# Optimization experiments

Hardware: AMD Instinct MI355X
Metric: run time of the kernel (lower is better)

The kernel has to match this reference:

```python
"""One inference step of a 2-layer hybrid decoder trunk (HGRN2 / mLSTM interleaved, squared-ReLU MLP).

Layer i uses token mixer (i mod 2): even layers = HGRN2 gated linear recurrence with state expansion,
odd layers = xLSTM mLSTM matrix memory. Every layer: x += mixer(rmsnorm(x)); x += mlp(rmsnorm(x)).
A final RMSNorm is applied. Two request groups share all weights:
  prompt: x_prompt (BATCH, SEQ, D_MODEL), starts from zero recurrent state.
  sample: x_sample (DEC_BATCH, DEC_SEQ, D_MODEL), continues from carried recurrent state.
Inputs (state):
  state_hgrn_S  (N_A, DEC_BATCH, HGRN_HEADS, HGRN_DK, HGRN_DV)   HGRN2 matrix state
  state_mlstm_C (N_B, DEC_BATCH, MLSTM_HEADS, MLSTM_DK, MLSTM_DV) stabilised mLSTM matrix memory
  state_mlstm_n (N_B, DEC_BATCH, MLSTM_HEADS, MLSTM_DK)           stabilised normaliser
  state_mlstm_m (N_B, DEC_BATCH, MLSTM_HEADS)                     running-max stabiliser
Returns the tuple
  (y_prompt (BATCH, SEQ, D_MODEL), y_sample (DEC_BATCH, DEC_SEQ, D_MODEL),
   S_prompt (N_A, BATCH, ...), C_prompt (N_B, BATCH, ...), n_prompt (N_B, BATCH, ...), m_prompt (N_B, BATCH, H),
   S_sample (N_A, DEC_BATCH, ...), C_sample, n_sample, m_sample)  -- same layouts as the state inputs.
"""
import math
import jax, jax.numpy as jnp
from jax import lax

D_MODEL = 1024
BATCH = 8
SEQ = 2048
DEPTH = 2
DEC_BATCH = 128
DEC_SEQ = 8

N_MIXERS = 2
N_A = (DEPTH + 1) // 2
N_B = DEPTH // 2
HGRN_HEADS = 8
HGRN_DK = 128
HGRN_DV = D_MODEL // HGRN_HEADS
MLSTM_HEADS = 8
MLSTM_DV = D_MODEL // MLSTM_HEADS
MLSTM_DK = MLSTM_DV // 2
D_FF = 4 * D_MODEL
CHUNK = 64
GATE_SOFTCAP = 15.0
EPS = 1e-6


F32 = jnp.float32


def rmsnorm(x, w):
    x32 = x.astype(F32)
    y = x32 * lax.rsqrt(jnp.mean(x32 * x32, axis=-1, keepdims=True) + EPS)
    return (y * w.astype(F32)).astype(x.dtype)


def head_rmsnorm(o, w):
    H, d = o.shape[-2], o.shape[-1]
    return o * lax.rsqrt(jnp.mean(o * o, axis=-1, keepdims=True) + EPS) * w.astype(F32).reshape(H, d)


def softcap(x, cap):
    return cap * jnp.tanh(x / cap)


def _to_chunks(a, L):
    B, T, H, d = a.shape
    return a.reshape(B, T // L, L, H, d).transpose(1, 0, 3, 2, 4)


def _from_chunks(a):
    NC, B, H, L, d = a.shape
    return a.transpose(1, 0, 3, 2, 4).reshape(B, NC * L, H, d)


def hgrn2_recurrence(q, k, v, log_f, S0):
    """S_t = diag(f_t) S_{t-1} + k_t v_t^T (k_t = 1 - f_t), o_t = S_t^T q_t, chunkwise with exact per-token causality.
    q, k, log_f: (B, T, H, DK); v: (B, T, H, DV); S0: (B, H, DK, DV). All float32."""
    T = q.shape[1]
    L = math.gcd(T, CHUNK)
    causal = jnp.tril(jnp.ones((L, L), dtype=bool))

    def step(S, inp):
        qc, kc, vc, fc = inp
        b = jnp.cumsum(fc, axis=2)
        diff = b[:, :, :, None, :] - b[:, :, None, :, :]
        decay = jnp.exp(jnp.where(causal[:, :, None], diff, -jnp.inf))
        A = jnp.einsum('bhtd,bhsd,bhtsd->bhts', qc, kc, decay)
        o = jnp.einsum('bhts,bhsv->bhtv', A, vc) + jnp.einsum('bhtd,bhdv->bhtv', qc * jnp.exp(b), S)
        bL = b[:, :, -1:, :]
        S_new = jnp.exp(bL[:, :, 0, :, None]) * S + jnp.einsum('bhsd,bhsv->bhdv', kc * jnp.exp(bL - b), vc)
        return S_new, o

    S_T, o = lax.scan(step, S0, (_to_chunks(q, L), _to_chunks(k, L), _to_chunks(v, L), _to_chunks(log_f, L)))
    return _from_chunks(o), S_T


def hgrn2_mixer(h, S0, w_in, lb, out_norm_w, w_out):
    B, T, _ = h.shape
    hk = HGRN_HEADS * HGRN_DK
    hv = HGRN_HEADS * HGRN_DV
    proj = h @ w_in
    q, f, i, g = jnp.split(proj, [hk, 2 * hk, 2 * hk + hv], axis=-1)
    forget = lb + (1.0 - lb) * jax.nn.sigmoid(f.astype(F32))
    log_f = jnp.log(forget)
    k = 1.0 - forget
    shp = lambda a, d: a.reshape(B, T, HGRN_HEADS, d)
    o, S_T = hgrn2_recurrence(shp(jax.nn.silu(q.astype(F32)), HGRN_DK), shp(k, HGRN_DK),
                              shp(i.astype(F32), HGRN_DV), shp(log_f, HGRN_DK), S0.astype(F32))
    o = head_rmsnorm(o, out_norm_w) * shp(jax.nn.silu(g.astype(F32)), HGRN_DV)
    out = o.reshape(B, T, hv).astype(h.dtype) @ w_out
    return out, S_T.astype(S0.dtype)


def mlstm_recurrence(q, k, v, log_i, log_f, C0, n0, m0):
    """Stabilised mLSTM, chunkwise-parallel, identical to the per-token recurrence
    m_t = max(logf_t + m_{t-1}, logi_t), C_t = e^{logf_t+m_{t-1}-m_t} C_{t-1} + e^{logi_t-m_t} k_t v_t^T, n likewise,
    h_t = (q_t C_t) / max(|q_t . n_t|, e^{-m_t}).
    q, k: (B, T, H, DK); v: (B, T, H, DV); log_i, log_f: (B, T, H)."""
    T = q.shape[1]
    L = math.gcd(T, CHUNK)
    causal = jnp.tril(jnp.ones((L, L), dtype=bool))

    def step(carry, inp):
        C, n, m = carry
        qc, kc, vc, ic, fc = inp
        ic = ic[..., 0]
        fc = fc[..., 0]
        b = jnp.cumsum(fc, axis=-1)
        logw = jnp.where(causal, b[..., :, None] - b[..., None, :] + ic[..., None, :], -jnp.inf)
        inter = b + m[..., None]
        m_t = jnp.maximum(inter, jnp.max(logw, axis=-1))
        w_intra = jnp.exp(logw - m_t[..., None])
        w_inter = jnp.exp(inter - m_t)
        s = jnp.einsum('bhtd,bhsd->bhts', qc, kc) * w_intra
        num = jnp.einsum('bhts,bhsv->bhtv', s, vc) + w_inter[..., None] * jnp.einsum('bhtd,bhdv->bhtv', qc, C)
        den = jnp.sum(s, axis=-1) + w_inter * jnp.einsum('bhtd,bhd->bht', qc, n)
        h = num / jnp.maximum(jnp.abs(den), jnp.exp(-m_t))[..., None]
        bL = b[..., -1]
        g = bL[..., None] - b + ic
        m_new = jnp.maximum(bL + m, jnp.max(g, axis=-1))
        ws = jnp.exp(g - m_new[..., None])
        wc = jnp.exp(bL + m - m_new)
        C_new = wc[..., None, None] * C + jnp.einsum('bhs,bhsd,bhsv->bhdv', ws, kc, vc)
        n_new = wc[..., None] * n + jnp.einsum('bhs,bhsd->bhd', ws, kc)
        return (C_new, n_new, m_new), h

    (C_T, n_T, m_T), h = lax.scan(
        step, (C0, n0, m0),
        (_to_chunks(q, L), _to_chunks(k, L), _to_chunks(v, L),
         _to_chunks(log_i[..., None], L), _to_chunks(log_f[..., None], L)))
    return _from_chunks(h), C_T, n_T, m_T


def mlstm_mixer(h, C0, n0, m0, w_in, gate_bias, out_norm_w, w_out):
    B, T, _ = h.shape
    H = MLSTM_HEADS
    qk = H * MLSTM_DK
    hv = H * MLSTM_DV
    proj = (h @ w_in).astype(F32)
    q, k, v, o, gi, gf = jnp.split(proj, [qk, 2 * qk, 2 * qk + hv, 2 * qk + 2 * hv, 2 * qk + 2 * hv + H], axis=-1)
    gb = gate_bias.astype(F32)
    log_i = softcap(gi + gb[:H], GATE_SOFTCAP)
    log_f = jax.nn.log_sigmoid(softcap(gf + gb[H:], GATE_SOFTCAP))
    q = q * (MLSTM_DK ** -0.5)
    hh, C_T, n_T, m_T = mlstm_recurrence(
        q.reshape(B, T, H, MLSTM_DK), k.reshape(B, T, H, MLSTM_DK), v.reshape(B, T, H, MLSTM_DV),
        log_i, log_f, C0.astype(F32), n0.astype(F32), m0.astype(F32))
    hh = head_rmsnorm(hh, out_norm_w) * jax.nn.sigmoid(o).reshape(B, T, H, MLSTM_DV)
    out = hh.reshape(B, T, hv).astype(h.dtype) @ w_out
    return out, C_T.astype(C0.dtype), n_T.astype(n0.dtype), m_T.astype(m0.dtype)


def sqrelu_mlp(x, w_up, w_down):
    return jnp.square(jax.nn.relu(x @ w_up)) @ w_down


def trunk(x, S_in, C_in, n_in, m_in, norm_mixer_w, norm_ffn_w, hgrn_w_in, hgrn_lower_bound_logits,
          hgrn_out_norm_w, hgrn_w_out, mlstm_w_in, mlstm_gate_bias, mlstm_out_norm_w, mlstm_w_out,
          ffn_w_up, ffn_w_down, final_norm_w):
    lower_bounds = jnp.cumsum(jax.nn.softmax(hgrn_lower_bound_logits.astype(F32), axis=0), axis=0)
    S_out, C_out, n_out, m_out = [], [], [], []
    for layer in range(DEPTH):
        hn = rmsnorm(x, norm_mixer_w[layer])
        j = layer // N_MIXERS
        if layer % N_MIXERS == 0:
            out, S = hgrn2_mixer(hn, S_in[j], hgrn_w_in[j], lower_bounds[layer], hgrn_out_norm_w[j], hgrn_w_out[j])
            S_out.append(S)
        else:
            out, C, n, m = mlstm_mixer(hn, C_in[j], n_in[j], m_in[j], mlstm_w_in[j], mlstm_gate_bias[j],
                                       mlstm_out_norm_w[j], mlstm_w_out[j])
            C_out.append(C)
            n_out.append(n)
            m_out.append(m)
        x = x + out
        x = x + sqrelu_mlp(rmsnorm(x, norm_ffn_w[layer]), ffn_w_up[layer], ffn_w_down[layer])
    y = rmsnorm(x, final_norm_w)
    return y, jnp.stack(S_out), jnp.stack(C_out), jnp.stack(n_out), jnp.stack(m_out)


def setup_inputs(seed: int = 0) -> dict:
    key = jax.random.key(seed)
    ks = jax.random.split(key, 24)
    nrm = lambda k, shape, s: jax.random.normal(k, shape, F32) * s
    hk = HGRN_HEADS * HGRN_DK
    hv = HGRN_HEADS * HGRN_DV
    qk = MLSTM_HEADS * MLSTM_DK
    mv = MLSTM_HEADS * MLSTM_DV
    H = MLSTM_HEADS
    gate_bias = jnp.concatenate([
        nrm(ks[10], (N_B, H), 0.1),
        3.0 + 3.0 * jax.random.uniform(ks[11], (N_B, H), F32)], axis=-1)
    return {
        "x_prompt": nrm(ks[0], (BATCH, SEQ, D_MODEL), 1.0),
        "x_sample": nrm(ks[1], (DEC_BATCH, DEC_SEQ, D_MODEL), 1.0),
        "state_hgrn_S": nrm(ks[2], (N_A, DEC_BATCH, HGRN_HEADS, HGRN_DK, HGRN_DV), 0.5),
        "state_mlstm_C": nrm(ks[3], (N_B, DEC_BATCH, MLSTM_HEADS, MLSTM_DK, MLSTM_DV), 0.3),
        "state_mlstm_n": nrm(ks[4], (N_B, DEC_BATCH, MLSTM_HEADS, MLSTM_DK), 0.3),
        "state_mlstm_m": jax.random.uniform(ks[5], (N_B, DEC_BATCH, MLSTM_HEADS), F32, -2.0, 2.0),
        "norm_mixer_w": 1.0 + nrm(ks[6], (DEPTH, D_MODEL), 0.02),
        "norm_ffn_w": 1.0 + nrm(ks[7], (DEPTH, D_MODEL), 0.02),
        "hgrn_w_in": nrm(ks[8], (N_A, D_MODEL, 2 * hk + 2 * hv), D_MODEL ** -0.5),
        "hgrn_lower_bound_logits": nrm(ks[9], (DEPTH + 1, hk), 0.1),
        "hgrn_out_norm_w": 1.0 + nrm(ks[12], (N_A, hv), 0.02),
        "hgrn_w_out": nrm(ks[13], (N_A, hv, D_MODEL), hv ** -0.5),
        "mlstm_w_in": nrm(ks[14], (N_B, D_MODEL, 2 * qk + 2 * mv + 2 * H), D_MODEL ** -0.5),
        "mlstm_gate_bias": gate_bias,
        "mlstm_out_norm_w": 1.0 + nrm(ks[15], (N_B, mv), 0.02),
        "mlstm_w_out": nrm(ks[16], (N_B, mv, D_MODEL), mv ** -0.5),
        "ffn_w_up": nrm(ks[17], (DEPTH, D_MODEL, D_FF), D_MODEL ** -0.5),
        "ffn_w_down": nrm(ks[18], (DEPTH, D_FF, D_MODEL), D_FF ** -0.5),
        "final_norm_w": 1.0 + nrm(ks[19], (D_MODEL,), 0.02),
    }


def reference(x_prompt, x_sample, state_hgrn_S, state_mlstm_C, state_mlstm_n, state_mlstm_m,
              norm_mixer_w, norm_ffn_w, hgrn_w_in, hgrn_lower_bound_logits, hgrn_out_norm_w, hgrn_w_out,
              mlstm_w_in, mlstm_gate_bias, mlstm_out_norm_w, mlstm_w_out, ffn_w_up, ffn_w_down, final_norm_w):
    Bp = x_prompt.shape[0]
    S0 = jnp.zeros((N_A, Bp) + state_hgrn_S.shape[2:], state_hgrn_S.dtype)
    C0 = jnp.zeros((N_B, Bp) + state_mlstm_C.shape[2:], state_mlstm_C.dtype)
    n0 = jnp.zeros((N_B, Bp) + state_mlstm_n.shape[2:], state_mlstm_n.dtype)
    m0 = jnp.zeros((N_B, Bp) + state_mlstm_m.shape[2:], state_mlstm_m.dtype)
    y_prompt, S_p, C_p, n_p, m_p = trunk(
        x_prompt, S0, C0, n0, m0, norm_mixer_w, norm_ffn_w, hgrn_w_in, hgrn_lower_bound_logits,
        hgrn_out_norm_w, hgrn_w_out, mlstm_w_in, mlstm_gate_bias, mlstm_out_norm_w, mlstm_w_out,
        ffn_w_up, ffn_w_down, final_norm_w)
    y_sample, S_s, C_s, n_s, m_s = trunk(
        x_sample, state_hgrn_S, state_mlstm_C, state_mlstm_n, state_mlstm_m, norm_mixer_w, norm_ffn_w,
        hgrn_w_in, hgrn_lower_bound_logits, hgrn_out_norm_w, hgrn_w_out, mlstm_w_in, mlstm_gate_bias,
        mlstm_out_norm_w, mlstm_w_out, ffn_w_up, ffn_w_down, final_norm_w)
    return (y_prompt, y_sample, S_p, C_p, n_p, m_p, S_s, C_s, n_s, m_s)
```

## Files before the change

### kernel.hip

```cpp
#include <hip/hip_runtime.h>
#include <cstdio>
#include <cstdint>
#include <cmath>
namespace pg8 {
#define PG8_LAS __attribute__((address_space(3)))
typedef unsigned short bf16_t;
typedef short bf16x8 __attribute__((ext_vector_type(8)));
typedef float f32x4 __attribute__((ext_vector_type(4)));
typedef unsigned u32x4 __attribute__((ext_vector_type(4)));
constexpr int BM = 256, BK = 64, HALF = 128, HTB = HALF * BK * 2  , STAGE_BYTES = 8 * HTB, NXCD = 8, WGM = 8;

__host__ __device__ __forceinline__ int lds_byte(int r, int c) { const int st = (r >> 4) * 2 + (c >> 5), rr = r & 15, cc = c & 31, ob = rr * 64 + cc * 2; return st * 1024 + (ob ^ (((ob >> 9) & 1) << 5)); }
__host__ __device__ __forceinline__ void stage_rc(int b, int& R, int& C) { const int st = b / 1024, sb = b % 1024, swz = sb ^ (((sb >> 9) & 1) << 5); R = (st >> 1) * 16 + swz / 64; C = (st & 1) * 32 + (swz % 64) / 2; }
__host__ __device__ __forceinline__ int perm32(int rho) { const int n = rho >> 4, i = rho & 15; return 8 * (i >> 2) + 4 * n + (i & 3); }

struct Unit { int pm, pn; };
struct Gemm { const bf16_t* A; const bf16_t* Bt; int M, N, K; };

struct StaticOrder {
    int nM, nN, nwg, G, c;
    __host__ __device__ void init(int M, int N, int G_, int c_) { nM = M / BM; nN = N / BM; nwg = nM * nN; G = G_; c = c_; }
    __host__ __device__ bool next(int i, Unit& u) const {
        const long L = (long)i * G + c; if (L >= nwg) return false;
        int wgid = (int)L; { const int q = nwg / NXCD, r = nwg % NXCD, xcd = wgid % NXCD, off = wgid / NXCD; wgid = (xcd < r ? xcd * (q + 1) : r * (q + 1) + (xcd - r) * q) + off; }
        const int nig = WGM * nN, gid = wgid / nig, fm = gid * WGM, gsz = (nM - fm) < WGM ? (nM - fm) : WGM;
        u.pm = fm + ((wgid % nig) % gsz); u.pn = (wgid % nig) / gsz; return true;
    }
    __device__ __forceinline__ void a_ready(const Unit&) const {}
    __device__ __forceinline__ void done(const Unit&) const {}
};

typedef unsigned u32x2 __attribute__((ext_vector_type(2)));
__device__ __forceinline__ unsigned f2bf_(float f) { unsigned u = __builtin_bit_cast(unsigned, f); return (u + 0x7fffu + ((u >> 16) & 1u)) >> 16; }
typedef float f32x2c_ __attribute__((ext_vector_type(2))); typedef __bf16 bf16x2c_ __attribute__((ext_vector_type(2)));
__device__ __forceinline__ unsigned pkbf(float lo, float hi) { f32x2c_ v = {lo, hi}; bf16x2c_ b = __builtin_convertvector(v, bf16x2c_); return __builtin_bit_cast(unsigned, b); }
__device__ __forceinline__ unsigned pkh(float lo, float hi) { const _Float16 a = (_Float16)lo, b = (_Float16)hi; return (unsigned)__builtin_bit_cast(unsigned short, a) | ((unsigned)__builtin_bit_cast(unsigned short, b) << 16); }
__device__ __forceinline__ float sigm(float x) { return __builtin_amdgcn_rcpf(1.0f + __expf(-x)); }
constexpr float NORM_EPS = 1e-6f;
constexpr int XROW0 = 16384;

struct EpiHgrnIn {
    static constexpr bool PERM = true, AFTER_DRAIN = false;
    bf16_t* Q; bf16_t* LF; bf16_t* V; bf16_t* G; const float* ss; const float* lb;
    template <int GRP> __device__ __forceinline__ void run(const f32x4 (&acc)[2][2][4][2], const Unit& u, int wr, int wc, int fr, int fq) const {
        const int row0 = u.pm * BM + wr * 64 + fr, gc0 = (u.pn & 3) * BM + wc * 32 + 8 * fq;
        bf16_t* dst = GRP == 0 ? Q : GRP == 1 ? LF : GRP == 2 ? V : G;
        f32x4 lbv[2][2];
        if (GRP == 1) {
#pragma unroll
            for (int bj = 0; bj < 2; ++bj)
#pragma unroll
                for (int n = 0; n < 2; ++n) lbv[bj][n] = *(const f32x4*)(lb + gc0 + bj * HALF + 4 * n);
        }
#pragma unroll
        for (int ai = 0; ai < 2; ++ai)
#pragma unroll
            for (int m = 0; m < 4; ++m) { const int row = row0 + ai * HALF + m * 16; const float rs = rsqrtf(ss[row] * (1.0f / 1024.0f) + NORM_EPS);
                bf16_t* rowp = dst + (size_t)row * 1024 + gc0;
#pragma unroll
                for (int bj = 0; bj < 2; ++bj) { float x[8];
#pragma unroll
                    for (int n = 0; n < 2; ++n)
#pragma unroll
                        for (int j = 0; j < 4; ++j) x[4 * n + j] = acc[ai][bj][m][n][j] * rs;
                    u32x4 w;
                    if (GRP == 0 || GRP == 3) {
#pragma unroll
                        for (int j = 0; j < 8; ++j) x[j] = x[j] * sigm(x[j]);
                    }
                    if (GRP == 1) {
#pragma unroll
                        for (int j = 0; j < 8; ++j) { const float l = lbv[bj][j >> 2][j & 3]; x[j] = __logf(l + (1.0f - l) * sigm(x[j])); }
                        w.x = pkh(x[0], x[1]); w.y = pkh(x[2], x[3]); w.z = pkh(x[4], x[5]); w.w = pkh(x[6], x[7]);
                    } else { w.x = pkbf(x[0], x[1]); w.y = pkbf(x[2], x[3]); w.z = pkbf(x[4], x[5]); w.w = pkbf(x[6], x[7]); }
                    *(u32x4*)(rowp + bj * HALF) = w; } }
    }
    __device__ __forceinline__ void operator()(const f32x4 (&acc)[2][2][4][2], const Unit& u, int wr, int wc, int fr, int fq) const {
        const int grp = u.pn >> 2;
        if (grp == 0) run<0>(acc, u, wr, wc, fr, fq); else if (grp == 1) run<1>(acc, u, wr, wc, fr, fq); else if (grp == 2) run<2>(acc, u, wr, wc, fr, fq); else run<3>(acc, u, wr, wc, fr, fq);
    }
    __device__ __forceinline__ void extra(const f32x4 (&accE)[2], const Unit& u, int wr, int wc, int fr, int fq) const {
        const int grp = u.pn >> 2, row = XROW0 + 16 * u.pm + fr, gc0 = (u.pn & 3) * BM + wr * HALF + wc * 32 + 8 * fq;
        const float rs = rsqrtf(ss[row] * (1.0f / 1024.0f) + NORM_EPS);
        float x[8];
#pragma unroll
        for (int j = 0; j < 8; ++j) x[j] = accE[j >> 2][j & 3] * rs;
        bf16_t* dst = grp == 0 ? Q : grp == 1 ? LF : grp == 2 ? V : G;
        u32x4 w;
        if (grp == 0 || grp == 3) {
#pragma unroll
            for (int j = 0; j < 8; ++j) x[j] = x[j] * sigm(x[j]);
        }
        if (grp == 1) {
#pragma unroll
            for (int j = 0; j < 8; ++j) { const float l = lb[gc0 + j]; x[j] = __logf(l + (1.0f - l) * sigm(x[j])); }
            w.x = pkh(x[0], x[1]); w.y = pkh(x[2], x[3]); w.z = pkh(x[4], x[5]); w.w = pkh(x[6], x[7]);
        } else { w.x = pkbf(x[0], x[1]); w.y = pkbf(x[2], x[3]); w.z = pkbf(x[4], x[5]); w.w = pkbf(x[6], x[7]); }
        *(u32x4*)(dst + (size_t)row * 1024 + gc0) = w;
    }
};

struct EpiMlstmIn {
    static constexpr bool PERM = true, AFTER_DRAIN = false;
    bf16_t* Qm; bf16_t* Km; bf16_t* Vm; bf16_t* Om; float* GT; const float* ss; const float* gb;
    template <int GRP> __device__ __forceinline__ void run(const f32x4 (&acc)[2][2][4][2], const Unit& u, int wr, int wc, int fr, int fq) const {
        const int row0 = u.pm * BM + wr * 64 + fr;
        const int ld = GRP < 2 ? 512 : 1024;
        const int tb = GRP == 0 ? 0 : GRP == 1 ? 2 : GRP == 2 ? 4 : 8;
        const int gc0 = (u.pn - tb) * BM + wc * 32 + 8 * fq;
        bf16_t* dst = GRP == 0 ? Qm : GRP == 1 ? Km : GRP == 2 ? Vm : Om;
#pragma unroll
        for (int ai = 0; ai < 2; ++ai)
#pragma unroll
            for (int m = 0; m < 4; ++m) { const int row = row0 + ai * HALF + m * 16; const float rs = rsqrtf(ss[row] * (1.0f / 1024.0f) + NORM_EPS);
                bf16_t* rowp = dst + (size_t)row * ld + gc0;
#pragma unroll
                for (int bj = 0; bj < 2; ++bj) { float x[8];
#pragma unroll
                    for (int n = 0; n < 2; ++n)
#pragma unroll
                        for (int j = 0; j < 4; ++j) x[4 * n + j] = acc[ai][bj][m][n][j] * rs;
                    if (GRP == 0) {
#pragma unroll
                        for (int j = 0; j < 8; ++j) x[j] *= 0.125f;
                    }
                    if (GRP == 3) {
#pragma unroll
                        for (int j = 0; j < 8; ++j) x[j] = sigm(x[j]);
                    }
                    u32x4 w; w.x = pkbf(x[0], x[1]); w.y = pkbf(x[2], x[3]); w.z = pkbf(x[4], x[5]); w.w = pkbf(x[6], x[7]);
                    *(u32x4*)(rowp + bj * HALF) = w; } }
    }
    __device__ __forceinline__ void gates(const f32x4 (&acc)[2][2][4][2], const Unit& u, int wr, int wc, int fr, int fq) const {
        if (wc != 0 || fq >= 2) return;
        const int row0 = u.pm * BM + wr * 64 + fr;
#pragma unroll
        for (int ai = 0; ai < 2; ++ai)
#pragma unroll
            for (int m = 0; m < 4; ++m) { const int row = row0 + ai * HALF + m * 16; const float rs = rsqrtf(ss[row] * (1.0f / 1024.0f) + NORM_EPS);
                float x[8];
#pragma unroll
                for (int n = 0; n < 2; ++n)
#pragma unroll
                    for (int j = 0; j < 4; ++j) x[4 * n + j] = acc[ai][0][m][n][j] * rs;
#pragma unroll
                for (int j = 0; j < 8; ++j) { const float y2 = (x[j] + gb[8 * fq + j]) * (2.0f / 15.0f); const float z = 15.0f - 30.0f * __builtin_amdgcn_rcpf(__expf(y2) + 1.0f); x[j] = fq == 0 ? z : -__logf(1.0f + __expf(-z)); }
                float* o = GT + (size_t)row * 16 + 8 * fq;
                *(f32x4*)o = (f32x4){x[0], x[1], x[2], x[3]}; *(f32x4*)(o + 4) = (f32x4){x[4], x[5], x[6], x[7]}; }
    }
    __device__ __forceinline__ void operator()(const f32x4 (&acc)[2][2][4][2], const Unit& u, int wr, int wc, int fr, int fq) const {
        const int pn = u.pn;
        if (pn < 2) run<0>(acc, u, wr, wc, fr, fq); else if (pn < 4) run<1>(acc, u, wr, wc, fr, fq); else if (pn < 8) run<2>(acc, u, wr, wc, fr, fq); else if (pn < 12) run<3>(acc, u, wr, wc, fr, fq); else gates(acc, u, wr, wc, fr, fq);
    }
    __device__ __forceinline__ void extra(const f32x4 (&accE)[2], const Unit& u, int wr, int wc, int fr, int fq) const {
        const int pn = u.pn, row = XROW0 + 16 * u.pm + fr;
        const float rs = rsqrtf(ss[row] * (1.0f / 1024.0f) + NORM_EPS);
        float x[8];
#pragma unroll
        for (int j = 0; j < 8; ++j) x[j] = accE[j >> 2][j & 3] * rs;
        if (pn == 12) {
            if (wr != 0 || wc != 0 || fq >= 2) return;
#pragma unroll
            for (int j = 0; j < 8; ++j) { const float y2 = (x[j] + gb[8 * fq + j]) * (2.0f / 15.0f); const float z = 15.0f - 30.0f * __builtin_amdgcn_rcpf(__expf(y2) + 1.0f); x[j] = fq == 0 ? z : -__logf(1.0f + __expf(-z)); }
            float* o = GT + (size_t)row * 16 + 8 * fq;
            *(f32x4*)o = (f32x4){x[0], x[1], x[2], x[3]}; *(f32x4*)(o + 4) = (f32x4){x[4], x[5], x[6], x[7]};
            return;
        }
        const int grp = pn < 2 ? 0 : pn < 4 ? 1 : pn < 8 ? 2 : 3, tb = grp == 0 ? 0 : grp == 1 ? 2 : grp == 2 ? 4 : 8, ld = grp < 2 ? 512 : 1024;
        const int gc0 = (pn - tb) * BM + wr * HALF + wc * 32 + 8 * fq;
        bf16_t* dst = grp == 0 ? Qm : grp == 1 ? Km : grp == 2 ? Vm : Om;
        if (grp == 0) {
#pragma unroll
            for (int j = 0; j < 8; ++j) x[j] *= 0.125f;
        }
        if (grp == 3) {
#pragma unroll
            for (int j = 0; j < 8; ++j) x[j] = sigm(x[j]);
        }
        u32x4 w; w.x = pkbf(x[0], x[1]); w.y = pkbf(x[2], x[3]); w.z = pkbf(x[4], x[5]); w.w = pkbf(x[6], x[7]);
        *(u32x4*)(dst + (size_t)row * ld + gc0) = w;
    }
};

struct EpiUp {
    static constexpr bool PERM = true, AFTER_DRAIN = false;
    bf16_t* U; const float* ss;
    __device__ __forceinline__ void operator()(const f32x4 (&acc)[2][2][4][2], const Unit& u, int wr, int wc, int fr, int fq) const {
        const int row0 = u.pm * BM + wr * 64 + fr, c0 = u.pn * BM + wc * 32 + 8 * fq;
#pragma unroll
        for (int ai = 0; ai < 2; ++ai)
#pragma unroll
            for (int m = 0; m < 4; ++m) { const int row = row0 + ai * HALF + m * 16; const float rs = rsqrtf(ss[row] * (1.0f / 1024.0f) + NORM_EPS);
                bf16_t* rowp = U + (size_t)row * 4096 + c0;
#pragma unroll
                for (int bj = 0; bj < 2; ++bj) { float x[8];
#pragma unroll
                    for (int n = 0; n < 2; ++n)
#pragma unroll
                        for (int j = 0; j < 4; ++j) { const float a = fmaxf(acc[ai][bj][m][n][j] * rs, 0.0f); x[4 * n + j] = a * a; }
                    u32x4 w; w.x = pkbf(x[0], x[1]); w.y = pkbf(x[2], x[3]); w.z = pkbf(x[4], x[5]); w.w = pkbf(x[6], x[7]);
                    *(u32x4*)(rowp + bj * HALF) = w; } }
    }
    __device__ __forceinline__ void extra(const f32x4 (&accE)[2], const Unit& u, int wr, int wc, int fr, int fq) const {
        const int row = XROW0 + 16 * u.pm + fr, c0 = u.pn * BM + wr * HALF + wc * 32 + 8 * fq;
        const float rs = rsqrtf(ss[row] * (1.0f / 1024.0f) + NORM_EPS);
        float x[8];
#pragma unroll
        for (int j = 0; j < 8; ++j) { const float a = fmaxf(accE[j >> 2][j & 3] * rs, 0.0f); x[j] = a * a; }
        u32x4 w; w.x = pkbf(x[0], x[1]); w.y = pkbf(x[2], x[3]); w.z = pkbf(x[4], x[5]); w.w = pkbf(x[6], x[7]);
        *(u32x4*)(U + (size_t)row * 4096 + c0) = w;
    }
};

struct EpiResid {
    static constexpr bool PERM = false, AFTER_DRAIN = false;
    const float* base0; const float* base1; float* X; bf16_t* Xb; float* ssq;
    __device__ __forceinline__ void operator()(const f32x4 (&acc)[2][2][4][2], const Unit& u, int wr, int wc, int fr, int fq) const {
        const int row0 = u.pm * BM + wr * 64 + fr, c0 = u.pn * BM + wc * 32 + 4 * fq;
        const float* bs = u.pm < 64 ? base0 : base1 - (size_t)16384 * 1024;
#pragma unroll
        for (int ai = 0; ai < 2; ++ai)
#pragma unroll
            for (int m = 0; m < 4; ++m) { const int row = row0 + ai * HALF + m * 16; const size_t off = (size_t)row * 1024 + c0; float s = 0.f;
#pragma unroll
                for (int bj = 0; bj < 2; ++bj)
#pragma unroll
                    for (int n = 0; n < 2; ++n) { const f32x4 b = *(const f32x4*)(bs + off + bj * HALF + n * 16); const f32x4 v = b + acc[ai][bj][m][n];
                        *(f32x4*)(X + off + bj * HALF + n * 16) = v; u32x2 w; w.x = pkbf(v[0], v[1]); w.y = pkbf(v[2], v[3]); *(u32x2*)(Xb + off + bj * HALF + n * 16) = w;
                        s += (v[0] * v[0] + v[1] * v[1]) + (v[2] * v[2] + v[3] * v[3]); }
                s += __shfl_xor(s, 16); s += __shfl_xor(s, 32);
                if (fq == 0) atomicAdd(ssq + row, s); }
    }
    __device__ __forceinline__ void extra(const f32x4 (&accE)[2], const Unit& u, int wr, int wc, int fr, int fq) const {
        const int row = XROW0 + 16 * u.pm + fr, c0 = u.pn * BM + wr * HALF + wc * 32 + 4 * fq;
        const float* bs = base1 - (size_t)XROW0 * 1024; const size_t off = (size_t)row * 1024 + c0; float s = 0.f;
#pragma unroll
        for (int n = 0; n < 2; ++n) { const f32x4 b = *(const f32x4*)(bs + off + n * 16); const f32x4 v = b + accE[n];
            *(f32x4*)(X + off + n * 16) = v; u32x2 w; w.x = pkbf(v[0], v[1]); w.y = pkbf(v[2], v[3]); *(u32x2*)(Xb + off + n * 16) = w;
            s += (v[0] * v[0] + v[1] * v[1]) + (v[2] * v[2] + v[3] * v[3]); }
        s += __shfl_xor(s, 16); s += __shfl_xor(s, 32);
        if (fq == 0) atomicAdd(ssq + row, s);
    }
};
template <class Epi, class Sched, bool ALIGN_EPI = false, bool SP2 = false>
__device__ __forceinline__ void gemm_phase(PG8_LAS unsigned char* lds, const Gemm g, const Sched& S, const Epi& E) {
    const int tid = threadIdx.x, wid = __builtin_amdgcn_readfirstlane(tid >> 6), lane = tid & 63, wr = wid >> 2, wc = wid & 3, fr = lane & 15, fq = lane >> 4;
    const int K = g.K, nt = K / BK;
    unsigned voffA[2], voffB[2];
#pragma unroll
    for (int i = 0; i < 2; ++i) { int R, C; stage_rc(tid * 16 + i * 8192, R, C); const int Rb = Epi::PERM ? ((R & ~31) + perm32(R & 31)) : R;
        voffA[i] = (unsigned)(R * K + C) * 2u; voffB[i] = (unsigned)(Rb * K + C) * 2u; }
    const size_t kstep = (size_t)(BK * 2);
    const size_t hstep = (size_t)HALF * K * 2;
    const size_t tstep = 2 * hstep;
    const unsigned ldsw = (unsigned)wid * 1024u;
    const int aoff = lds_byte(wr * 64 + fr, fq * 8), boff = lds_byte(wc * 32 + fr, fq * 8);
#define PG8_SA(b, h) (((b) * 2 + (h)) * HTB)
#define PG8_SB(b, h) ((4 + (b) * 2 + (h)) * HTB)
#define PG8_STAGE(bufoff, gbase, voff) do { _Pragma("unroll") for (int _i = 0; _i < 2; ++_i) \
        __builtin_amdgcn_global_load_lds((const unsigned*)((const char*)(gbase) + (voff)[_i]), (PG8_LAS unsigned*)(lds + (bufoff) + ldsw + _i * 8192), 16, 0, 0); } while (0)
#define PG8_LDA(dst, b, h) do { _Pragma("unroll") for (int m = 0; m < 4; ++m) _Pragma("unroll") for (int k = 0; k < 2; ++k) dst[m][k] = *(const PG8_LAS bf16x8*)(lds + PG8_SA(b, h) + aoff + m * 2048 + k * 1024); } while (0)
#define PG8_LDB(dst, b, h) do { _Pragma("unroll") for (int n = 0; n < 2; ++n) _Pragma("unroll") for (int k = 0; k < 2; ++k) dst[n][k] = *(const PG8_LAS bf16x8*)(lds + PG8_SB(b, h) + boff + n * 2048 + k * 1024); } while (0)
#define PG8_MMA(ai, bj, At, Bt) do { __builtin_amdgcn_s_setprio(1); _Pragma("unroll") for (int m = 0; m < 4; ++m) _Pragma("unroll") for (int n = 0; n < 2; ++n) _Pragma("unroll") for (int k = 0; k < 2; ++k) \
        acc[ai][bj][m][n] = __builtin_amdgcn_mfma_f32_16x16x32_bf16(Bt[n][k], At[m][k], acc[ai][bj][m][n], 0, 0, 0); __builtin_amdgcn_s_setprio(0); } while (0)
#define PG8_WAIT_V(n) asm volatile("s_waitcnt vmcnt(" #n ")" ::: "memory")
#define PG8_WAIT_L(n) asm volatile("s_waitcnt lgkmcnt(" #n ")" ::: "memory")
#define PG8_BAR __builtin_amdgcn_s_barrier()
#define PG8_SCHED __builtin_amdgcn_sched_barrier(0)
    Unit cur, nxt; int ui = 0;
    if (!S.next(0, cur)) return;
    f32x4 acc[2][2][4][2];
#pragma unroll
    for (int a = 0; a < 2; ++a)
#pragma unroll
        for (int b = 0; b < 2; ++b)
#pragma unroll
            for (int m = 0; m < 4; ++m)
#pragma unroll
                for (int n = 0; n < 2; ++n) acc[a][b][m][n] = (f32x4){0.f, 0.f, 0.f, 0.f};
    bf16x8 At[4][2], B0[2][2], B1[2][2];
    const char* cA = (const char*)g.A + (size_t)cur.pm * tstep; const char* cB = (const char*)g.Bt + (size_t)cur.pn * tstep;
    S.a_ready(cur);
    if constexpr (SP2) {
        PG8_STAGE(PG8_SB(0, 0), cB, voffB); PG8_STAGE(PG8_SB(0, 1), cB + hstep, voffB); PG8_STAGE(PG8_SA(0, 0), cA, voffA); PG8_STAGE(PG8_SA(0, 1), cA + hstep, voffA);
        if (wr == 1) PG8_BAR;
        PG8_WAIT_V(2); PG8_BAR;
        PG8_STAGE(PG8_SB(1, 0), cB + kstep, voffB); PG8_STAGE(PG8_SA(1, 0), cA + kstep, voffA); PG8_STAGE(PG8_SB(1, 1), cB + hstep + kstep, voffB);
        PG8_WAIT_V(6); PG8_BAR;
    } else {
        PG8_STAGE(PG8_SB(0, 0), cB, voffB); PG8_STAGE(PG8_SA(0, 0), cA, voffA); PG8_STAGE(PG8_SB(0, 1), cB + hstep, voffB); PG8_STAGE(PG8_SA(0, 1), cA + hstep, voffA);
        if (wr == 1) PG8_BAR;
        PG8_WAIT_V(4); PG8_BAR;
        PG8_STAGE(PG8_SB(1, 0), cB + kstep, voffB); PG8_STAGE(PG8_SA(1, 0), cA + kstep, voffA); PG8_STAGE(PG8_SB(1, 1), cB + hstep + kstep, voffB);
        PG8_WAIT_V(6); PG8_BAR;
    }
    for (;;) {
        const bool has_next = S.next(ui + 1, nxt);
        const char* nA = has_next ? (const char*)g.A + (size_t)nxt.pm * tstep : cA; const char* nB = has_next ? (const char*)g.Bt + (size_t)nxt.pn * tstep : cB;
        for (int t = 0; t < nt; t += 2) {
            const bool last = (t == nt - 2);
            const char* a1 = cA + (size_t)(t + 1) * kstep;
            const char* a2 = last ? nA : cA + (size_t)(t + 2) * kstep; const char* b2 = last ? nB : cB + (size_t)(t + 2) * kstep;
            const char* a3 = a2 + kstep; const char* b3 = b2 + kstep;
            if (last && has_next) S.a_ready(nxt);
            if constexpr (SP2) {
            PG8_LDB(B0, 0, 0); PG8_LDB(B1, 0, 1); PG8_SCHED; PG8_LDA(At, 0, 0); PG8_STAGE(PG8_SA(1, 1), a1 + hstep, voffA);
            PG8_WAIT_V(8); PG8_WAIT_L(0); PG8_BAR; PG8_MMA(0, 0, At, B0); PG8_MMA(0, 1, At, B1); PG8_BAR; PG8_SCHED;
            PG8_LDA(At, 0, 1); PG8_STAGE(PG8_SB(0, 0), b2, voffB); PG8_STAGE(PG8_SB(0, 1), b2 + hstep, voffB); PG8_STAGE(PG8_SA(0, 0), a2, voffA);
            PG8_WAIT_V(8); PG8_WAIT_L(0); PG8_BAR; PG8_MMA(1, 0, At, B0); PG8_MMA(1, 1, At, B1); PG8_BAR; PG8_SCHED;
            PG8_LDB(B0, 1, 0); PG8_LDB(B1, 1, 1); PG8_SCHED; PG8_LDA(At, 1, 0); PG8_STAGE(PG8_SA(0, 1), a2 + hstep, voffA);
            PG8_WAIT_V(8); PG8_WAIT_L(0); PG8_BAR; PG8_MMA(0, 0, At, B0); PG8_MMA(0, 1, At, B1); PG8_BAR; PG8_SCHED;
            PG8_LDA(At, 1, 1); PG8_STAGE(PG8_SB(1, 0), b3, voffB); PG8_STAGE(PG8_SB(1, 1), b3 + hstep, voffB); PG8_STAGE(PG8_SA(1, 0), a3, voffA);
            PG8_WAIT_V(8); PG8_WAIT_L(0); PG8_BAR; PG8_MMA(1, 0, At, B0); PG8_MMA(1, 1, At, B1); PG8_BAR; PG8_SCHED;
            } else {
            PG8_LDB(B0, 0, 0); PG8_SCHED; PG8_LDA(At, 0, 0); PG8_STAGE(PG8_SA(1, 1), a1 + hstep, voffA);
            PG8_WAIT_L(8); PG8_BAR; PG8_WAIT_L(0); PG8_MMA(0, 0, At, B0); PG8_BAR; PG8_SCHED;
            PG8_LDB(B1, 0, 1); PG8_STAGE(PG8_SB(0, 0), b2, voffB);
            PG8_BAR; PG8_WAIT_L(0); PG8_MMA(0, 1, At, B1); PG8_BAR;
            PG8_LDA(At, 0, 1); PG8_STAGE(PG8_SA(0, 0), a2, voffA);
            PG8_BAR; PG8_WAIT_L(0); PG8_MMA(1, 0, At, B0); PG8_BAR; PG8_SCHED;
            PG8_STAGE(PG8_SB(0, 1), b2 + hstep, voffB);
            PG8_WAIT_V(6); PG8_BAR; PG8_MMA(1, 1, At, B1); PG8_BAR;
            PG8_LDB(B0, 1, 0); PG8_SCHED; PG8_LDA(At, 1, 0); PG8_STAGE(PG8_SA(0, 1), a2 + hstep, voffA);
            PG8_WAIT_L(8); PG8_BAR; PG8_WAIT_L(0); PG8_MMA(0, 0, At, B0); PG8_BAR; PG8_SCHED;
            PG8_LDB(B1, 1, 1); PG8_STAGE(PG8_SB(1, 0), b3, voffB);
            PG8_BAR; PG8_WAIT_L(0); PG8_MMA(0, 1, At, B1); PG8_BAR;
            PG8_LDA(At, 1, 1); PG8_STAGE(PG8_SA(1, 0), a3, voffA);
            PG8_BAR; PG8_WAIT_L(0); PG8_MMA(1, 0, At, B0); PG8_BAR; PG8_SCHED;
            PG8_STAGE(PG8_SB(1, 1), b3 + hstep, voffB);
            PG8_WAIT_V(6); PG8_BAR; PG8_MMA(1, 1, At, B1); PG8_BAR;
            }
        }
        if constexpr (ALIGN_EPI) { if (wr == 0) PG8_BAR; }
        if constexpr (!Epi::AFTER_DRAIN) { E(acc, cur, wr, wc, fr, fq); S.done(cur); }
        if (!has_next) break;
#pragma unroll
        for (int a = 0; a < 2; ++a)
#pragma unroll
            for (int b = 0; b < 2; ++b)
#pragma unroll
                for (int m = 0; m < 4; ++m)
#pragma unroll
                    for (int n = 0; n < 2; ++n) acc[a][b][m][n] = (f32x4){0.f, 0.f, 0.f, 0.f};
        cur = nxt; cA = nA; cB = nB; ++ui;
        if constexpr (ALIGN_EPI) { if (wr == 1) PG8_BAR; }
    }
    PG8_WAIT_V(0);
    if constexpr (!ALIGN_EPI) { if (wr == 0) PG8_BAR; }
    PG8_BAR;
    if constexpr (Epi::AFTER_DRAIN) { E.fused(acc, cur, wr, wc, fr, fq, lds, wid, lane); S.done(cur); }
#undef PG8_SA
#undef PG8_SB
#undef PG8_STAGE
#undef PG8_LDA
#undef PG8_LDB
#undef PG8_MMA
#undef PG8_WAIT_V
#undef PG8_WAIT_L
#undef PG8_BAR
#undef PG8_SCHED
}
template <class Epi, class Sched>
__device__ __forceinline__ void gemm_phase_x(PG8_LAS unsigned char* lds, const Gemm g, const int Mx, const Sched& S, const Epi& E) {
    const int tid = threadIdx.x, wid = __builtin_amdgcn_readfirstlane(tid >> 6), lane = tid & 63, wr = wid >> 2, wc = wid & 3, fr = lane & 15, fq = lane >> 4;
    const int K = g.K, nt = K / BK;
    unsigned voffA, voffB, voffE;
    { int R, C; stage_rc(tid * 16, R, C); const int Rb = Epi::PERM ? ((R & ~31) + perm32(R & 31)) : R;
        voffA = (unsigned)(R * K + C) * 2u; voffB = (unsigned)(Rb * K + C) * 2u; }
    { const int b = tid * 4; int R, C; stage_rc(b & ~15, R, C); C += (b & 15) >> 1; voffE = (unsigned)(R * K + C) * 2u; }
    const size_t kstep = (size_t)(BK * 2);
    const size_t hstep = (size_t)HALF * K * 2;
    const size_t tstep = 2 * hstep;
    const size_t qstep = (size_t)64 * K * 2;
    const size_t estep = (size_t)16 * K * 2;
    const unsigned ldsw = (unsigned)wid * 1024u;
    const int aoff = lds_byte(wr * 64 + fr, fq * 8), boff = lds_byte(wc * 32 + fr, fq * 8), eoff = lds_byte(fr, fq * 8);
    constexpr int ES0 = 135168;
#define PG8_SA(b, h) (((b) * 2 + (h)) * HTB)
#define PG8_SB(b, h) ((4 + (b) * 2 + (h)) * HTB)
#define PG8_STAGE(bufoff, gbase, voff) do { _Pragma("unroll") for (int _i = 0; _i < 2; ++_i) \
        __builtin_amdgcn_global_load_lds((const unsigned*)((const char*)(gbase) + (size_t)_i * qstep + (voff)), (PG8_LAS unsigned*)(lds + (bufoff) + ldsw + _i * 8192), 16, 0, 0); } while (0)
#define PG8_STAGE_E(b, gbase) __builtin_amdgcn_global_load_lds((const unsigned*)((const char*)(gbase) + voffE), (PG8_LAS unsigned*)(lds + ES0 + (b) * 2048 + wid * 256), 4, 0, 0)
#define PG8_LDA(dst, b, h) do { _Pragma("unroll") for (int m = 0; m < 4; ++m) _Pragma("unroll") for (int k = 0; k < 2; ++k) dst[m][k] = *(const PG8_LAS bf16x8*)(lds + PG8_SA(b, h) + aoff + m * 2048 + k * 1024); } while (0)
#define PG8_LDB(dst, b, h) do { _Pragma("unroll") for (int n = 0; n < 2; ++n) _Pragma("unroll") for (int k = 0; k < 2; ++k) dst[n][k] = *(const PG8_LAS bf16x8*)(lds + PG8_SB(b, h) + boff + n * 2048 + k * 1024); } while (0)
#define PG8_LDE(dst, b) do { _Pragma("unroll") for (int k = 0; k < 2; ++k) dst[k] = *(const PG8_LAS bf16x8*)(lds + ES0 + (b) * 2048 + eoff + k * 1024); } while (0)
#define PG8_MMA(ai, bj, At, Bt) do { __builtin_amdgcn_s_setprio(1); _Pragma("unroll") for (int m = 0; m < 4; ++m) _Pragma("unroll") for (int n = 0; n < 2; ++n) _Pragma("unroll") for (int k = 0; k < 2; ++k) \
        acc[ai][bj][m][n] = __builtin_amdgcn_mfma_f32_16x16x32_bf16(Bt[n][k], At[m][k], acc[ai][bj][m][n], 0, 0, 0); __builtin_amdgcn_s_setprio(0); } while (0)
#define PG8_MMA_E(Bt) do { _Pragma("unroll") for (int n = 0; n < 2; ++n) _Pragma("unroll") for (int k = 0; k < 2; ++k) accE[n] = __builtin_amdgcn_mfma_f32_16x16x32_bf16(Bt[n][k], Et[k], accE[n], 0, 0, 0); } while (0)
#define PG8_WAIT_V(n) asm volatile("s_waitcnt vmcnt(" #n ")" ::: "memory")
#define PG8_WAIT_L(n) asm volatile("s_waitcnt lgkmcnt(" #n ")" ::: "memory")
#define PG8_BAR __builtin_amdgcn_s_barrier()
#define PG8_SCHED __builtin_amdgcn_sched_barrier(0)
    Unit cur, nxt; int ui = 0;
    if (!S.next(0, cur)) return;
    f32x4 acc[2][2][4][2], accE[2];
#pragma unroll
    for (int a = 0; a < 2; ++a)
#pragma unroll
        for (int b = 0; b < 2; ++b)
#pragma unroll
            for (int m = 0; m < 4; ++m)
#pragma unroll
                for (int n = 0; n < 2; ++n) acc[a][b][m][n] = (f32x4){0.f, 0.f, 0.f, 0.f};
    accE[0] = (f32x4){0.f, 0.f, 0.f, 0.f}; accE[1] = accE[0];
    bf16x8 At[4][2], B0[2][2], B1[2][2], Et[2];
    const char* cA = (const char*)g.A + (size_t)cur.pm * tstep; const char* cB = (const char*)g.Bt + (size_t)cur.pn * tstep;
    const char* cE = (const char*)g.A + (size_t)Mx * K * 2 + (size_t)cur.pm * estep;
    S.a_ready(cur);
    PG8_STAGE(PG8_SB(0, 0), cB, voffB); PG8_STAGE(PG8_SB(0, 1), cB + hstep, voffB); PG8_STAGE(PG8_SA(0, 0), cA, voffA); PG8_STAGE_E(0, cE); PG8_STAGE(PG8_SA(0, 1), cA + hstep, voffA);
    if (wr == 1) PG8_BAR;
    PG8_WAIT_V(2); PG8_BAR;
    PG8_STAGE(PG8_SB(1, 0), cB + kstep, voffB); PG8_STAGE(PG8_SA(1, 0), cA + kstep, voffA); PG8_STAGE(PG8_SB(1, 1), cB + hstep + kstep, voffB);
    PG8_WAIT_V(6); PG8_BAR;
    for (;;) {
        const bool has_next = S.next(ui + 1, nxt);
        const char* nA = has_next ? (const char*)g.A + (size_t)nxt.pm * tstep : cA; const char* nB = has_next ? (const char*)g.Bt + (size_t)nxt.pn * tstep : cB;
        const char* nE = has_next ? (const char*)g.A + (size_t)Mx * K * 2 + (size_t)nxt.pm * estep : cE;
        for (int t = 0; t < nt; t += 2) {
            const bool last = (t == nt - 2);
            const char* a1 = cA + (size_t)(t + 1) * kstep;
            const char* a2 = last ? nA : cA + (size_t)(t + 2) * kstep; const char* b2 = last ? nB : cB + (size_t)(t + 2) * kstep; const char* e2 = last ? nE : cE + (size_t)(t + 2) * kstep;
            const char* a3 = a2 + kstep; const char* b3 = b2 + kstep; const char* e1 = cE + (size_t)(t + 1) * kstep;
            if (last && has_next) S.a_ready(nxt);
            PG8_LDB(B0, 0, 0); PG8_LDB(B1, 0, 1); PG8_SCHED; PG8_LDA(At, 0, 0); PG8_STAGE_E(1, e1); PG8_STAGE(PG8_SA(1, 1), a1 + hstep, voffA);
            PG8_WAIT_V(9); PG8_WAIT_L(0); PG8_BAR; PG8_MMA(0, 0, At, B0); PG8_MMA(0, 1, At, B1); PG8_SCHED; PG8_LDE(Et, 0); PG8_WAIT_L(0); if (wr == 0) PG8_MMA_E(B0); else PG8_MMA_E(B1); PG8_BAR; PG8_SCHED;
            PG8_LDA(At, 0, 1); PG8_STAGE(PG8_SB(0, 0), b2, voffB); PG8_STAGE(PG8_SB(0, 1), b2 + hstep, voffB); PG8_STAGE(PG8_SA(0, 0), a2, voffA);
            PG8_WAIT_V(8); PG8_WAIT_L(0); PG8_BAR; PG8_MMA(1, 0, At, B0); PG8_MMA(1, 1, At, B1); PG8_BAR; PG8_SCHED;
            PG8_LDB(B0, 1, 0); PG8_LDB(B1, 1, 1); PG8_SCHED; PG8_LDA(At, 1, 0); PG8_STAGE_E(0, e2); PG8_STAGE(PG8_SA(0, 1), a2 + hstep, voffA);
            PG8_WAIT_V(9); PG8_WAIT_L(0); PG8_BAR; PG8_MMA(0, 0, At, B0); PG8_MMA(0, 1, At, B1); PG8_SCHED; PG8_LDE(Et, 1); PG8_WAIT_L(0); if (wr == 0) PG8_MMA_E(B0); else PG8_MMA_E(B1); PG8_BAR; PG8_SCHED;
            PG8_LDA(At, 1, 1); PG8_STAGE(PG8_SB(1, 0), b3, voffB); PG8_STAGE(PG8_SB(1, 1), b3 + hstep, voffB); PG8_STAGE(PG8_SA(1, 0), a3, voffA);
            PG8_WAIT_V(8); PG8_WAIT_L(0); PG8_BAR; PG8_MMA(1, 0, At, B0); PG8_MMA(1, 1, At, B1); PG8_BAR; PG8_SCHED;
        }
        if (wr == 0) PG8_BAR;
        E(acc, cur, wr, wc, fr, fq); E.extra(accE, cur, wr, wc, fr, fq); S.done(cur);
        if (!has_next) break;
#pragma unroll
        for (int a = 0; a < 2; ++a)
#pragma unroll
            for (int b = 0; b < 2; ++b)
#pragma unroll
                for (int m = 0; m < 4; ++m)
#pragma unroll
                    for (int n = 0; n < 2; ++n) acc[a][b][m][n] = (f32x4){0.f, 0.f, 0.f, 0.f};
        accE[0] = (f32x4){0.f, 0.f, 0.f, 0.f}; accE[1] = accE[0];
        cur = nxt; cA = nA; cB = nB; cE = nE; ++ui;
        if (wr == 1) PG8_BAR;
    }
    PG8_WAIT_V(0);
    PG8_BAR;
#undef PG8_SA
#undef PG8_SB
#undef PG8_STAGE
#undef PG8_STAGE_E
#undef PG8_LDA
#undef PG8_LDB
#undef PG8_LDE
#undef PG8_MMA
#undef PG8_MMA_E
#undef PG8_WAIT_V
#undef PG8_WAIT_L
#undef PG8_BAR
#undef PG8_SCHED
}
}
constexpr int NWAVES = 8;
#ifndef MK_N_LAUNCHES
#define MK_N_LAUNCHES 1
#endif
constexpr int N_PHASES = 12;
constexpr int MROWS = 17408, MP = 16384, DM = 1024, DFF = 4096, NIN1 = 3088, NIN1P = 3328;
constexpr size_t MiB = 1u << 20;
constexpr size_t WS_CTL = 0, CTL_ZERO_BYTES = 1 * MiB;
constexpr size_t WS_SS = 128 * 1024;
constexpr size_t WS_LB = 1 * MiB;
constexpr size_t WS_WIN0 = 2 * MiB, WS_WOUT0 = 10 * MiB, WS_WUP0 = 12 * MiB, WS_WDN0 = 20 * MiB, WS_WIN1 = 28 * MiB, WS_WOUT1 = 35 * MiB, WS_WUP1 = 37 * MiB, WS_WDN1 = 45 * MiB;
constexpr size_t WS_XB = 53 * MiB;
constexpr size_t WS_ACT = 87 * MiB;
constexpr size_t ACT_T = (size_t)MROWS * 1024 * 2;
constexpr size_t WS_Q = WS_ACT, WS_LF = WS_ACT + ACT_T, WS_V = WS_ACT + 2 * ACT_T, WS_G = WS_ACT + 3 * ACT_T;
constexpr size_t WS_QM = WS_ACT, WS_KM = WS_ACT + ACT_T / 2, WS_VM = WS_ACT + ACT_T, WS_OM = WS_ACT + 2 * ACT_T, WS_GT = WS_ACT + 3 * ACT_T;
constexpr size_t WS_END = WS_ACT + 4 * ACT_T;
static_assert(WS_END <= 224 * MiB, "d_ws map");
constexpr int CW_BAR = 4096;
constexpr size_t OUT_Y = 0, OUT_SP = 17825792, OUT_CP = 18874368, OUT_NP = 19398656, OUT_MP = 19402752, OUT_SS = 19402816, OUT_CS = 36180032, OUT_NS = 44568640, OUT_MS = 44634176, OUT_END = 44635200;
constexpr int RING_BYTES = 131072, LDSCTL_OFF = RING_BYTES, MISC_OFF = LDSCTL_OFF + 320, LDS_BYTES = 147456;

#define GAS __attribute__((address_space(1)))
#define LAS __attribute__((address_space(3)))
typedef unsigned short bf16;
typedef unsigned v4u __attribute__((ext_vector_type(4)));
typedef unsigned v2u __attribute__((ext_vector_type(2)));
typedef float f32x4 __attribute__((ext_vector_type(4)));
typedef float f32x2 __attribute__((ext_vector_type(2)));
typedef short bf16x8 __attribute__((ext_vector_type(8)));
typedef GAS unsigned gu32;
#define RLX_AGENT __ATOMIC_RELAXED, __HIP_MEMORY_SCOPE_AGENT
#define LDS_WAIT() asm volatile("s_waitcnt lgkmcnt(0)" ::: "memory")
#define VM_WAIT() asm volatile("s_waitcnt vmcnt(0)" ::: "memory")
__device__ __forceinline__ unsigned f2bf(float f) { unsigned u = __builtin_bit_cast(unsigned, f); return (u + 0x7fffu + ((u >> 16) & 1u)) >> 16; }
typedef __bf16 bf16x2c __attribute__((ext_vector_type(2)));
__device__ __forceinline__ unsigned pk2(float lo, float hi) { f32x2 v = {lo, hi}; bf16x2c b = __builtin_convertvector(v, bf16x2c); return __builtin_bit_cast(unsigned, b); }
__device__ __forceinline__ float bflo(unsigned w) { return __builtin_bit_cast(float, w << 16); }
__device__ __forceinline__ float bfhi(unsigned w) { return __builtin_bit_cast(float, w & 0xffff0000u); }
__device__ __forceinline__ float bf1(unsigned short h) { return __builtin_bit_cast(float, (unsigned)h << 16); }
__device__ __forceinline__ float hlo(unsigned w) { return (float)__builtin_bit_cast(_Float16, (unsigned short)(w & 0xffffu)); }
__device__ __forceinline__ float hhi(unsigned w) { return (float)__builtin_bit_cast(_Float16, (unsigned short)(w >> 16)); }
__device__ __forceinline__ float h1(unsigned short h) { return (float)__builtin_bit_cast(_Float16, h); }

#define XB_TMO      128
#define XB_XCNT(j)  (256  + 64 * (j))
#define XB_XSUB(j)  (1280 + 64 * (j))
#define XB_XGEN(j)  (2304 + 64 * (j))
#define XB_TOP      3328
#define XB_TOPGEN   3392
#define XCD_BAR_WORDS 3456
#define XB_SPIN_CAP (1u << 18)
__device__ __forceinline__ unsigned xb_ld(unsigned* p)              { return __hip_atomic_load(p, __ATOMIC_RELAXED, __HIP_MEMORY_SCOPE_AGENT); }
__device__ __forceinline__ unsigned xb_add(unsigned* p, unsigned v) { return __hip_atomic_fetch_add(p, v, __ATOMIC_RELAXED, __HIP_MEMORY_SCOPE_AGENT); }
__device__ __forceinline__ unsigned xb_xcc_id() { return (unsigned)__builtin_amdgcn_s_getreg((3 << 11) | 20) & 0xFu; }
#define XB_SPIN(cond, bar) do { unsigned _sp = 0; while (cond) { __builtin_amdgcn_s_sleep(1); \
    if ((++_sp & 255u) == 0u) { if (xb_ld(&(bar)[XB_TMO])) break; if (_sp > XB_SPIN_CAP) { atomicAdd(&(bar)[XB_TMO], 1u); break; } } } } while (0)
struct XcdBarrier { unsigned* bar; unsigned x; volatile LAS unsigned* st; };
__device__ __forceinline__ XcdBarrier xcd_barrier_post(unsigned* bar, volatile LAS unsigned* st) {
    XcdBarrier b; b.bar = bar; b.x = xb_xcc_id(); b.st = st;
    if (threadIdx.x == 0) (void)xb_add(&bar[XB_XCNT(b.x)], 1u);
    return b;
}
__device__ __forceinline__ void xcd_barrier_complete(unsigned* bar, unsigned x, unsigned& nloc, unsigned& nx) {
    const unsigned G = gridDim.x * gridDim.y * gridDim.z;
    unsigned sum, cnt, mine, sp = 0u;
    for (;;) {
        sum = 0u; cnt = 0u; mine = 0u;
#pragma unroll
        for (unsigned j = 0; j < 16; ++j) { const unsigned c = xb_ld(&bar[XB_XCNT(j)]); sum += c; cnt += (c > 0u) ? 1u : 0u; mine = (j == x) ? c : mine; }
        if (sum == G) break;
        __builtin_amdgcn_s_sleep(1);
        if ((++sp & 255u) == 0u) { if (xb_ld(&bar[XB_TMO])) break; if (sp > XB_SPIN_CAP) { atomicAdd(&bar[XB_TMO], 1u); break; } }
    }
    nloc = mine > 0u ? mine : 1u; nx = cnt > 0u ? cnt : 1u;
}
__device__ __forceinline__ void xcd_barrier(const XcdBarrier& b) {
    asm volatile("s_waitcnt vmcnt(0)" ::: "memory");
    __syncthreads();
    if (threadIdx.x == 0) {
        unsigned* bar = b.bar;
        __builtin_amdgcn_s_waitcnt(0);
        unsigned nloc = b.st[0], nx = b.st[1];
        if (nloc == 0u) { xcd_barrier_complete(bar, b.x, nloc, nx); b.st[0] = nloc; b.st[1] = nx; }
        const unsigned old = xb_add(&bar[XB_XSUB(b.x)], 1u);
        const unsigned gen = old / nloc;
        if (old + 1u == (gen + 1u) * nloc) {
            __builtin_amdgcn_fence(__ATOMIC_RELEASE, "agent");
            asm volatile("s_waitcnt vmcnt(0)" ::: "memory");
            const unsigned og = xb_add(&bar[XB_TOP], 1u);
            const unsigned tg = og / nx;
            if (og + 1u == (tg + 1u) * nx) xb_add(&bar[XB_TOPGEN], 1u);
            else XB_SPIN(xb_ld(&bar[XB_TOPGEN]) == tg, bar);
            __builtin_amdgcn_fence(__ATOMIC_ACQUIRE, "agent");
            xb_add(&bar[XB_XGEN(b.x)], 1u);
            asm volatile("s_waitcnt vmcnt(0)" ::: "memory");
        } else {
            XB_SPIN(xb_ld(&bar[XB_XGEN(b.x)]) == gen, bar);
            __builtin_amdgcn_fence(__ATOMIC_ACQUIRE, "agent");
            asm volatile("s_waitcnt vmcnt(0)" ::: "memory");
        }
    }
    __syncthreads();
}

__device__ __forceinline__ float wave_sum(float v) {
#pragma unroll
    for (int o = 1; o < 64; o <<= 1) v += __shfl_xor(v, o);
    return v;
}
__device__ __forceinline__ void p0_transpose_item(const float* W, int K, int N, const float* sc, bf16* WT, LAS float* scr, int item, int lane) {
    const int nblk = (N + 31) / 32, kb = item / nblk, nb = item % nblk, k0 = 64 * kb, n0 = 32 * nb;
    const bool nok = (n0 + (lane & 31)) < N;
#pragma unroll 8
    for (int i = 0; i < 32; ++i) { const int kk = 2 * i + (lane >> 5); float v = nok ? W[(size_t)(k0 + kk) * N + n0 + (lane & 31)] : 0.f; if (sc) v *= sc[k0 + kk]; scr[kk * 33 + (lane & 31)] = v; }
    LDS_WAIT(); asm volatile("" ::: "memory");
    const int c = lane & 7;
#pragma unroll
    for (int j = 0; j < 4; ++j) { const int n = (lane >> 3) + 8 * j; const LAS float* s = scr + (8 * c) * 33 + n;
        v4u o; o.x = pk2(s[0 * 33], s[1 * 33]); o.y = pk2(s[2 * 33], s[3 * 33]); o.z = pk2(s[4 * 33], s[5 * 33]); o.w = pk2(s[6 * 33], s[7 * 33]);
        *(GAS v4u*)(WT + (size_t)(n0 + n) * K + k0 + 8 * c) = o; }
    LDS_WAIT(); asm volatile("" ::: "memory");
}
#define MFMA16(a, b, c) __builtin_amdgcn_mfma_f32_16x16x32_bf16((a), (b), (c), 0, 0, 0)
#define LDSV(T, off) (*(LAS T*)(lds + (off)))
#define LDSF(off) (*(const LAS bf16x8*)(lds + (off)))
#define BAR_LDS() do { asm volatile("s_waitcnt lgkmcnt(0)" ::: "memory"); __builtin_amdgcn_s_barrier(); asm volatile("" ::: "memory"); } while (0)
namespace hg {
constexpr int QP = 0, KP = QP + 64 * 272, KPPT = KP + 64 * 272, VT = KPPT + 128 * 144, AM = VT + 128 * 144, ST = AM + 64 * 144, GT = ST + 128 * 272, DEC = GT + 8 * 128 * 4, NP = DEC + 512, END = NP + 512;
static_assert(END <= RING_BYTES, "hgrn LDS");
}
__device__ __forceinline__ void hgrn_prompt_item(LAS unsigned char* lds, int b, int h, const bf16* Qb, const bf16* LFb, const bf16* Vb, const bf16* Gb, bf16* Ob, const float* onw, float* S_out) {
    using namespace hg;
    const int tid = threadIdx.x, lane = tid & 63, w = __builtin_amdgcn_readfirstlane(tid >> 6), fr = lane & 15, fq = lane >> 4;
    const int tb = w & 3, wh = w >> 2;
    const size_t rowb = (size_t)b * 2048;
    const int colp = h * 128 + 2 * lane;
    __syncthreads();
    for (int i = tid; i < 128 * 272 / 4; i += 512) LDSV(unsigned, ST + 4 * i) = 0u;
    __syncthreads();
    f32x4 sacc[8];
#pragma unroll
    for (int j = 0; j < 8; ++j) sacc[j] = (f32x4){0.f, 0.f, 0.f, 0.f};
    f32x4 wn[4];
#pragma unroll
    for (int j = 0; j < 4; ++j) wn[j] = *(const f32x4*)(onw + h * 128 + (4 * wh + j) * 16 + 4 * fq);
    unsigned rq[8], rl[8], rv[8];
#pragma unroll
    for (int i = 0; i < 8; ++i) { const size_t e = (rowb + 8 * w + i) * 1024 + colp; rq[i] = *(const unsigned*)(Qb + e); rl[i] = *(const unsigned*)(LFb + e); rv[i] = *(const unsigned*)(Vb + e); }
    for (int c = 0; c < 32; ++c) {
        float c0[8], c1[8]; { float a0 = 0.f, a1 = 0.f;
#pragma unroll
            for (int i = 0; i < 8; ++i) { a0 += hlo(rl[i]); a1 += hhi(rl[i]); c0[i] = a0; c1[i] = a1; }
            LDSV(f32x2, GT + (w * 128 + 2 * lane) * 4) = (f32x2){a0, a1}; }
        BAR_LDS();
        float pre0 = 0.f, pre1 = 0.f, tot0 = 0.f, tot1 = 0.f;
#pragma unroll
        for (int g = 0; g < 8; ++g) { const f32x2 x = LDSV(f32x2, GT + (g * 128 + 2 * lane) * 4); tot0 += x.x; tot1 += x.y; if (g < w) { pre0 += x.x; pre1 += x.y; } }
        if (w == 0) LDSV(f32x2, DEC + 2 * lane * 4) = (f32x2){__expf(tot0), __expf(tot1)};
        { unsigned kk0[4], kk1[4], vv0[4], vv1[4]; float pk0 = 0.f, pk1 = 0.f;
#pragma unroll
            for (int i = 0; i < 8; ++i) {
                const float b0 = pre0 + c0[i], b1 = pre1 + c1[i];
                const float k0 = 1.0f - __expf(hlo(rl[i])), k1 = 1.0f - __expf(hhi(rl[i]));
                const float e0 = __expf(b0), e1 = __expf(b1), n0 = __expf(-b0), n1 = __expf(-b1), l0 = __expf(tot0 - b0), l1 = __expf(tot1 - b1);
                LDSV(unsigned, QP + (8 * w + i) * 272 + 4 * lane) = pk2(bflo(rq[i]) * e0, bfhi(rq[i]) * e1);
                LDSV(unsigned, KP + (8 * w + i) * 272 + 4 * lane) = pk2(k0 * n0, k1 * n1);
                const float x0 = k0 * l0, x1 = k1 * l1;
                if (i & 1) { kk0[i >> 1] = pk2(pk0, x0); kk1[i >> 1] = pk2(pk1, x1); vv0[i >> 1] = (rv[i - 1] & 0xffffu) | (rv[i] << 16); vv1[i >> 1] = (rv[i - 1] >> 16) | (rv[i] & 0xffff0000u); }
                else { pk0 = x0; pk1 = x1; }
            }
            LDSV(v4u, KPPT + (2 * lane) * 144 + 16 * w) = (v4u){kk0[0], kk0[1], kk0[2], kk0[3]};
            LDSV(v4u, KPPT + (2 * lane + 1) * 144 + 16 * w) = (v4u){kk1[0], kk1[1], kk1[2], kk1[3]};
            LDSV(v4u, VT + (2 * lane) * 144 + 16 * w) = (v4u){vv0[0], vv0[1], vv0[2], vv0[3]};
            LDSV(v4u, VT + (2 * lane + 1) * 144 + 16 * w) = (v4u){vv1[0], vv1[1], vv1[2], vv1[3]}; }
        const size_t orow = (rowb + (size_t)c * 64 + tb * 16 + fr) * 1024 + h * 128 + 4 * fq;
        v2u rg[4];
#pragma unroll
        for (int j = 0; j < 4; ++j) rg[j] = *(const v2u*)(Gb + orow + (4 * wh + j) * 16);
        if (c + 1 < 32) {
#pragma unroll
            for (int i = 0; i < 8; ++i) { const size_t e = (rowb + (size_t)(c + 1) * 64 + 8 * w + i) * 1024 + colp; rq[i] = *(const unsigned*)(Qb + e); rl[i] = *(const unsigned*)(LFb + e); rv[i] = *(const unsigned*)(Vb + e); }
        }
        BAR_LDS();
#pragma unroll
        for (int j = 0; j < 2; ++j) { const int sb = 2 * wh + j; f32x4 a = (f32x4){0.f, 0.f, 0.f, 0.f};
            if (sb <= tb) {
#pragma unroll
                for (int kk = 0; kk < 4; ++kk) a = MFMA16(LDSF(KP + (sb * 16 + fr) * 272 + kk * 64 + fq * 16), LDSF(QP + (tb * 16 + fr) * 272 + kk * 64 + fq * 16), a);
                const int t = tb * 16 + fr, s0 = sb * 16 + 4 * fq;
#pragma unroll
                for (int r = 0; r < 4; ++r) if (s0 + r > t) a[r] = 0.f;
            }
            LDSV(v2u, AM + (tb * 16 + fr) * 144 + (sb * 16 + 4 * fq) * 2) = (v2u){pk2(a[0], a[1]), pk2(a[2], a[3])}; }
        BAR_LDS();
        f32x4 oacc[4];
        { bf16x8 bA[2], bQ[4];
#pragma unroll
            for (int kk = 0; kk < 2; ++kk) bA[kk] = LDSF(AM + (tb * 16 + fr) * 144 + kk * 64 + fq * 16);
#pragma unroll
            for (int kk = 0; kk < 4; ++kk) bQ[kk] = LDSF(QP + (tb * 16 + fr) * 272 + kk * 64 + fq * 16);
#pragma unroll
            for (int j = 0; j < 4; ++j) { const int dvb = 4 * wh + j; f32x4 a = (f32x4){0.f, 0.f, 0.f, 0.f};
#pragma unroll
                for (int kk = 0; kk < 2; ++kk) a = MFMA16(LDSF(VT + (dvb * 16 + fr) * 144 + kk * 64 + fq * 16), bA[kk], a);
#pragma unroll
                for (int kk = 0; kk < 4; ++kk) a = MFMA16(LDSF(ST + (dvb * 16 + fr) * 272 + kk * 64 + fq * 16), bQ[kk], a);
                oacc[j] = a; } }
        { float ss = 0.f;
#pragma unroll
            for (int j = 0; j < 4; ++j) ss += (oacc[j][0] * oacc[j][0] + oacc[j][1] * oacc[j][1]) + (oacc[j][2] * oacc[j][2] + oacc[j][3] * oacc[j][3]);
            ss += __shfl_xor(ss, 16); ss += __shfl_xor(ss, 32);
            if (fq == 0) LDSV(float, NP + ((tb * 16 + fr) * 2 + wh) * 4) = ss; }
        { const f32x4 dec = LDSV(f32x4, DEC + (16 * w + 4 * fq) * 4); bf16x8 aK[2];
#pragma unroll
            for (int kk = 0; kk < 2; ++kk) aK[kk] = LDSF(KPPT + (16 * w + fr) * 144 + kk * 64 + fq * 16);
#pragma unroll
            for (int j = 0; j < 8; ++j) { f32x4 a = sacc[j] * dec;
#pragma unroll
                for (int kk = 0; kk < 2; ++kk) a = MFMA16(aK[kk], LDSF(VT + (j * 16 + fr) * 144 + kk * 64 + fq * 16), a);
                sacc[j] = a; } }
        BAR_LDS();
        { const f32x2 p = LDSV(f32x2, NP + (tb * 16 + fr) * 8); const float rstd = rsqrtf((p.x + p.y) * (1.0f / 128.0f) + 1e-6f);
#pragma unroll
            for (int j = 0; j < 4; ++j) { const f32x4 o = oacc[j] * rstd * wn[j];
                *(v2u*)(Ob + orow + (4 * wh + j) * 16) = (v2u){pk2(o[0] * bflo(rg[j].x), o[1] * bfhi(rg[j].x)), pk2(o[2] * bflo(rg[j].y), o[3] * bfhi(rg[j].y))}; } }
#pragma unroll
        for (int j = 0; j < 8; ++j) LDSV(v2u, ST + (j * 16 + fr) * 272 + (16 * w + 4 * fq) * 2) = (v2u){pk2(sacc[j][0], sacc[j][1]), pk2(sacc[j][2], sacc[j][3])};
    }
    float* so = S_out + (size_t)(b * 8 + h) * 128 * 128;
#pragma unroll
    for (int j = 0; j < 8; ++j)
#pragma unroll
        for (int r = 0; r < 4; ++r) so[(size_t)(16 * w + 4 * fq + r) * 128 + j * 16 + fr] = sacc[j][r];
}
__device__ __forceinline__ void hgrn_sample_item(LAS unsigned char* lds, int b, int h, const bf16* Qb, const bf16* LFb, const bf16* Vb, const bf16* Gb, bf16* Ob, const float* onw, const float* S_in, float* S_out) {
    constexpr int FKQ = 0, VS = 16384, RED = 20480;
    const int tid = threadIdx.x, lane = tid & 63, w = __builtin_amdgcn_readfirstlane(tid >> 6), c4 = tid & 31, dg = tid >> 5;
    const size_t rowb = (size_t)MP + (size_t)b * 8;
    __syncthreads();
#pragma unroll
    for (int e = tid; e < 1024; e += 512) { const int t = e >> 7, d = e & 127; const size_t g = (rowb + t) * 1024 + h * 128 + d;
        const float f = __expf(h1(LFb[g])); LDSV(f32x4, FKQ + e * 16) = (f32x4){f, 1.0f - f, bf1(Qb[g]), 0.f}; LDSV(float, VS + e * 4) = bf1(Vb[g]); }
    const size_t sbase = ((size_t)(b * 8 + h) * 128 + 8 * dg) * 128 + 4 * c4;
    f32x4 s[8], po[8];
#pragma unroll
    for (int i = 0; i < 8; ++i) s[i] = *(const f32x4*)(S_in + sbase + (size_t)i * 128);
    __syncthreads();
#pragma unroll
    for (int t = 0; t < 8; ++t) { const f32x4 vv = LDSV(f32x4, VS + (t * 128 + 4 * c4) * 4); f32x4 p = (f32x4){0.f, 0.f, 0.f, 0.f};
#pragma unroll
        for (int i = 0; i < 8; ++i) { const f32x4 x = LDSV(f32x4, FKQ + (t * 128 + 8 * dg + i) * 16); s[i] = s[i] * x[0] + vv * x[1]; p += s[i] * x[2]; }
        po[t] = p; }
#pragma unroll
    for (int t = 0; t < 8; ++t) LDSV(f32x4, RED + ((dg * 8 + t) * 128 + 4 * c4) * 4) = po[t];
#pragma unroll
    for (int i = 0; i < 8; ++i) *(f32x4*)(S_out + sbase + (size_t)i * 128) = s[i];
    __syncthreads();
    { const int t = w; float o0 = 0.f, o1 = 0.f;
#pragma unroll
        for (int g = 0; g < 16; ++g) { const f32x2 x = LDSV(f32x2, RED + ((g * 8 + t) * 128 + 2 * lane) * 4); o0 += x.x; o1 += x.y; }
        const float rstd = rsqrtf(wave_sum(o0 * o0 + o1 * o1) * (1.0f / 128.0f) + 1e-6f);
        const size_t g = (rowb + t) * 1024 + h * 128 + 2 * lane; const unsigned gg = *(const unsigned*)(Gb + g);
        *(unsigned*)(Ob + g) = pk2(o0 * rstd * onw[h * 128 + 2 * lane] * bflo(gg), o1 * rstd * onw[h * 128 + 2 * lane + 1] * bfhi(gg)); }
}
namespace ml {
constexpr int Q = 0, K = Q + 64 * 144, KWT = K + 64 * 144, AM = KWT + 64 * 144, VTE = AM + 64 * 144, CTE = VTE + 144 * 144, AS = CTE + 144 * 144, MT = AS + 256, WI = MT + 256, EM = WI + 256, WS = EM + 256, DEN = WS + 256, SC = DEN + 256, NP = SC + 16, END = NP + 512;
static_assert(END <= RING_BYTES, "mlstm LDS");
}
__device__ __forceinline__ void mlstm_prompt_item(LAS unsigned char* lds, int b, int h, const bf16* Qm, const bf16* Km, const bf16* Vm, const bf16* Om, const float* GTg, bf16* Hb, const float* onw, float* C_out, float* n_out, float* m_out) {
    using namespace ml;
    const int tid = threadIdx.x, lane = tid & 63, w = __builtin_amdgcn_readfirstlane(tid >> 6), fr = lane & 15, fq = lane >> 4;
    const int tb = w & 3, wh = w >> 2;
    const size_t rowb = (size_t)b * 2048;
    const int dp = tid & 31, tg4 = tid >> 5;
    __syncthreads();
    for (int i = tid; i < 144 * 144 / 4; i += 512) { LDSV(unsigned, CTE + 4 * i) = 0u; const int row = (4 * i) / 144; LDSV(unsigned, VTE + 4 * i) = row == 128 ? 0x3f803f80u : 0u; }
    __syncthreads();
    f32x4 cacc[5];
#pragma unroll
    for (int j = 0; j < 5; ++j) cacc[j] = (f32x4){0.f, 0.f, 0.f, 0.f};
    f32x4 wn[4];
#pragma unroll
    for (int j = 0; j < 4; ++j) wn[j] = *(const f32x4*)(onw + h * 128 + (4 * wh + j) * 16 + 4 * fq);
    float m_prev = 0.f;
    unsigned rq[4], rk[4], rv[8]; float gli = 0.f, glf = 0.f;
#pragma unroll
    for (int i = 0; i < 4; ++i) { const size_t e = (rowb + 4 * tg4 + i) * 512 + h * 64 + 2 * dp; rq[i] = *(const unsigned*)(Qm + e); rk[i] = *(const unsigned*)(Km + e); }
#pragma unroll
    for (int i = 0; i < 8; ++i) rv[i] = *(const unsigned*)(Vm + (rowb + 8 * w + i) * 1024 + h * 128 + 2 * lane);
    if (w == 0) { gli = GTg[(rowb + lane) * 16 + h]; glf = GTg[(rowb + lane) * 16 + 8 + h]; }
    for (int c = 0; c < 32; ++c) {
        if (w == 0) {
            float bs = glf;
#pragma unroll
            for (int o = 1; o < 64; o <<= 1) { const float x = __shfl_up(bs, o); if (lane >= o) bs += x; }
            const float a = gli - bs; float pm = a;
#pragma unroll
            for (int o = 1; o < 64; o <<= 1) { const float x = __shfl_up(pm, o); if (lane >= o) pm = fmaxf(pm, x); }
            const float Mt = fmaxf(m_prev, pm), M63 = __shfl(Mt, 63), b63 = __shfl(bs, 63);
            LDSV(float, AS + 4 * lane) = a; LDSV(float, MT + 4 * lane) = Mt; LDSV(float, WI + 4 * lane) = __expf(m_prev - Mt); LDSV(float, EM + 4 * lane) = __expf(-(bs + Mt)); LDSV(float, WS + 4 * lane) = __expf(a - M63);
            if (lane == 0) { LDSV(float, SC) = __expf(m_prev - M63); LDSV(float, SC + 4) = b63 + M63; }
        }
#pragma unroll
        for (int i = 0; i < 4; ++i) { LDSV(unsigned, Q + (4 * tg4 + i) * 144 + 4 * dp) = rq[i]; LDSV(unsigned, K + (4 * tg4 + i) * 144 + 4 * dp) = rk[i]; }
        LDSV(v4u, VTE + (2 * lane) * 144 + 16 * w) = (v4u){(rv[0] & 0xffffu) | (rv[1] << 16), (rv[2] & 0xffffu) | (rv[3] << 16), (rv[4] & 0xffffu) | (rv[5] << 16), (rv[6] & 0xffffu) | (rv[7] << 16)};
        LDSV(v4u, VTE + (2 * lane + 1) * 144 + 16 * w) = (v4u){(rv[0] >> 16) | (rv[1] & 0xffff0000u), (rv[2] >> 16) | (rv[3] & 0xffff0000u), (rv[4] >> 16) | (rv[5] & 0xffff0000u), (rv[6] >> 16) | (rv[7] & 0xffff0000u)};
        BAR_LDS();
        { const f32x4 ws = LDSV(f32x4, WS + 16 * tg4);
            LDSV(v2u, KWT + (2 * dp) * 144 + 8 * tg4) = (v2u){pk2(bflo(rk[0]) * ws[0], bflo(rk[1]) * ws[1]), pk2(bflo(rk[2]) * ws[2], bflo(rk[3]) * ws[3])};
            LDSV(v2u, KWT + (2 * dp + 1) * 144 + 8 * tg4) = (v2u){pk2(bfhi(rk[0]) * ws[0], bfhi(rk[1]) * ws[1]), pk2(bfhi(rk[2]) * ws[2], bfhi(rk[3]) * ws[3])}; }
        const float wc = LDSV(float, SC), m_next = LDSV(float, SC + 4);
        const size_t orow = (rowb + (size_t)c * 64 + tb * 16 + fr) * 1024 + h * 128 + 4 * fq;
        v2u rg[4];
#pragma unroll
        for (int j = 0; j < 4; ++j) rg[j] = *(const v2u*)(Om + orow + (4 * wh + j) * 16);
        if (c + 1 < 32) { const size_t r1 = rowb + (size_t)(c + 1) * 64;
#pragma unroll
            for (int i = 0; i < 4; ++i) { const size_t e = (r1 + 4 * tg4 + i) * 512 + h * 64 + 2 * dp; rq[i] = *(const unsigned*)(Qm + e); rk[i] = *(const unsigned*)(Km + e); }
#pragma unroll
            for (int i = 0; i < 8; ++i) rv[i] = *(const unsigned*)(Vm + (r1 + 8 * w + i) * 1024 + h * 128 + 2 * lane);
            if (w == 0) { gli = GTg[(r1 + lane) * 16 + h]; glf = GTg[(r1 + lane) * 16 + 8 + h]; }
        }
        BAR_LDS();
        { const float Mt = LDSV(float, MT + (tb * 16 + fr) * 4);
#pragma unroll
            for (int j = 0; j < 2; ++j) { const int sb = 2 * wh + j; f32x4 a = (f32x4){0.f, 0.f, 0.f, 0.f};
                if (sb <= tb) {
#pragma unroll
                    for (int kk = 0; kk < 2; ++kk) a = MFMA16(LDSF(K + (sb * 16 + fr) * 144 + kk * 64 + fq * 16), LDSF(Q + (tb * 16 + fr) * 144 + kk * 64 + fq * 16), a);
                    const int t = tb * 16 + fr, s0 = sb * 16 + 4 * fq; const f32x4 as = LDSV(f32x4, AS + s0 * 4);
#pragma unroll
                    for (int r = 0; r < 4; ++r) a[r] = (s0 + r > t) ? 0.f : a[r] * __expf(as[r] - Mt);
                }
                LDSV(v2u, AM + (tb * 16 + fr) * 144 + (sb * 16 + 4 * fq) * 2) = (v2u){pk2(a[0], a[1]), pk2(a[2], a[3])}; } }
        BAR_LDS();
        f32x4 num[5];
        { bf16x8 bA[2], bQ[2]; const float wi = LDSV(float, WI + (tb * 16 + fr) * 4);
#pragma unroll
            for (int kk = 0; kk < 2; ++kk) { bA[kk] = LDSF(AM + (tb * 16 + fr) * 144 + kk * 64 + fq * 16); bQ[kk] = LDSF(Q + (tb * 16 + fr) * 144 + kk * 64 + fq * 16); }
#pragma unroll
            for (int j = 0; j < 5; ++j) { if (j == 4 && wh != 0) break; const int dvb = j == 4 ? 8 : 4 * wh + j; f32x4 a1 = (f32x4){0.f, 0.f, 0.f, 0.f}, a2 = a1;
#pragma unroll
                for (int kk = 0; kk < 2; ++kk) { a1 = MFMA16(LDSF(VTE + (dvb * 16 + fr) * 144 + kk * 64 + fq * 16), bA[kk], a1); a2 = MFMA16(LDSF(CTE + (dvb * 16 + fr) * 144 + kk * 64 + fq * 16), bQ[kk], a2); }
                num[j] = a1 + a2 * wi; }
            if (wh == 0 && fq == 0) LDSV(float, DEN + (tb * 16 + fr) * 4) = num[4][0]; }
        { bf16x8 aK[2];
#pragma unroll
            for (int kk = 0; kk < 2; ++kk) aK[kk] = LDSF(KWT + (16 * tb + fr) * 144 + kk * 64 + fq * 16);
#pragma unroll
            for (int j = 0; j < 5; ++j) { if (j == 4 && wh != 0) break; const int dvb = j == 4 ? 8 : 4 * wh + j; f32x4 a = cacc[j] * wc;
#pragma unroll
                for (int kk = 0; kk < 2; ++kk) a = MFMA16(aK[kk], LDSF(VTE + (dvb * 16 + fr) * 144 + kk * 64 + fq * 16), a);
                cacc[j] = a; } }
        BAR_LDS();
        { const float dn = fmaxf(fabsf(LDSV(float, DEN + (tb * 16 + fr) * 4)), LDSV(float, EM + (tb * 16 + fr) * 4)); const float inv = 1.0f / dn; float ss = 0.f;
#pragma unroll
            for (int j = 0; j < 4; ++j) { num[j] = num[j] * inv; ss += (num[j][0] * num[j][0] + num[j][1] * num[j][1]) + (num[j][2] * num[j][2] + num[j][3] * num[j][3]); }
            ss += __shfl_xor(ss, 16); ss += __shfl_xor(ss, 32);
            if (fq == 0) LDSV(float, NP + ((tb * 16 + fr) * 2 + wh) * 4) = ss; }
        BAR_LDS();
        { const f32x2 p = LDSV(f32x2, NP + (tb * 16 + fr) * 8); const float rstd = rsqrtf((p.x + p.y) * (1.0f / 128.0f) + 1e-6f);
#pragma unroll
            for (int j = 0; j < 4; ++j) { const f32x4 o = num[j] * rstd * wn[j];
                *(v2u*)(Hb + orow + (4 * wh + j) * 16) = (v2u){pk2(o[0] * bflo(rg[j].x), o[1] * bfhi(rg[j].x)), pk2(o[2] * bflo(rg[j].y), o[3] * bfhi(rg[j].y))}; } }
#pragma unroll
        for (int j = 0; j < 5; ++j) { if (j == 4 && wh != 0) break; const int dvb = j == 4 ? 8 : 4 * wh + j;
            LDSV(v2u, CTE + (dvb * 16 + fr) * 144 + (16 * tb + 4 * fq) * 2) = (v2u){pk2(cacc[j][0], cacc[j][1]), pk2(cacc[j][2], cacc[j][3])}; }
        m_prev = m_next;
    }
    float* co = C_out + (size_t)(b * 8 + h) * 64 * 128;
#pragma unroll
    for (int j = 0; j < 4; ++j)
#pragma unroll
        for (int r = 0; r < 4; ++r) co[(size_t)(16 * tb + 4 * fq + r) * 128 + (4 * wh + j) * 16 + fr] = cacc[j][r];
    if (wh == 0 && fr == 0) {
#pragma unroll
        for (int r = 0; r < 4; ++r) n_out[(size_t)(b * 8 + h) * 64 + 16 * tb + 4 * fq + r] = cacc[4][r]; }
    if (tid == 0) m_out[b * 8 + h] = m_prev;
}
__device__ __forceinline__ void mlstm_sample_item(LAS unsigned char* lds, int b, int h, const bf16* Qm, const bf16* Km, const bf16* Vm, const bf16* Om, const float* GTg, bf16* Hb, const float* onw,
                                                  const float* C_in, const float* n_in, const float* m_in, float* C_out, float* n_out, float* m_out) {
    constexpr int KQ = 0, VS = 4096, SCL = 8192, DENR = 8320, RED = 20480;
    const int tid = threadIdx.x, lane = tid & 63, w = __builtin_amdgcn_readfirstlane(tid >> 6), c4 = tid & 31, dg = tid >> 5;
    const size_t rowb = (size_t)MP + (size_t)b * 8;
    __syncthreads();
    { const int t = tid >> 6, d = tid & 63; const size_t g = (rowb + t) * 512 + h * 64 + d; LDSV(f32x2, KQ + tid * 8) = (f32x2){bf1(Km[g]), bf1(Qm[g])}; }
#pragma unroll
    for (int e = tid; e < 1024; e += 512) { const int t = e >> 7, d = e & 127; LDSV(float, VS + e * 4) = bf1(Vm[(rowb + t) * 1024 + h * 128 + d]); }
    if (tid == 0) { float m = m_in[b * 8 + h];
        for (int t = 0; t < 8; ++t) { const float li = GTg[(rowb + t) * 16 + h], lf = GTg[(rowb + t) * 16 + 8 + h]; const float mn = fmaxf(lf + m, li);
            LDSV(f32x4, SCL + t * 16) = (f32x4){__expf(lf + m - mn), __expf(li - mn), __expf(-mn), 0.f}; m = mn; }
        m_out[b * 8 + h] = m; }
    const size_t cbase = ((size_t)(b * 8 + h) * 64 + 4 * dg) * 128 + 4 * c4;
    f32x4 cc[4], pn[8]; float nn[4], pd[8];
#pragma unroll
    for (int i = 0; i < 4; ++i) { cc[i] = *(const f32x4*)(C_in + cbase + (size_t)i * 128); nn[i] = n_in[(size_t)(b * 8 + h) * 64 + 4 * dg + i]; }
    __syncthreads();
#pragma unroll
    for (int t = 0; t < 8; ++t) { const f32x4 vv = LDSV(f32x4, VS + (t * 128 + 4 * c4) * 4); const f32x4 sc = LDSV(f32x4, SCL + t * 16); f32x4 p = (f32x4){0.f, 0.f, 0.f, 0.f}; float d = 0.f;
#pragma unroll
        for (int i = 0; i < 4; ++i) { const f32x2 kq = LDSV(f32x2, KQ + (t * 64 + 4 * dg + i) * 8); const float ik = sc[1] * kq.x;
            cc[i] = cc[i] * sc[0] + vv * ik; p += cc[i] * kq.y; nn[i] = nn[i] * sc[0] + ik; d += nn[i] * kq.y; }
        pn[t] = p; pd[t] = d; }
#pragma unroll
    for (int t = 0; t < 8; ++t) { LDSV(f32x4, RED + ((dg * 8 + t) * 128 + 4 * c4) * 4) = pn[t]; if (c4 == 0) LDSV(float, DENR + (dg * 8 + t) * 4) = pd[t]; }
#pragma unroll
    for (int i = 0; i < 4; ++i) { *(f32x4*)(C_out + cbase + (size_t)i * 128) = cc[i]; if (c4 == 0) n_out[(size_t)(b * 8 + h) * 64 + 4 * dg + i] = nn[i]; }
    __syncthreads();
    { const int t = w; float o0 = 0.f, o1 = 0.f, dn = 0.f;
#pragma unroll
        for (int g = 0; g < 16; ++g) { const f32x2 x = LDSV(f32x2, RED + ((g * 8 + t) * 128 + 2 * lane) * 4); o0 += x.x; o1 += x.y; dn += LDSV(float, DENR + (g * 8 + t) * 4); }
        const float inv = 1.0f / fmaxf(fabsf(dn), LDSV(f32x4, SCL + t * 16)[2]); o0 *= inv; o1 *= inv;
        const float rstd = rsqrtf(wave_sum(o0 * o0 + o1 * o1) * (1.0f / 128.0f) + 1e-6f);
        const size_t g = (rowb + t) * 1024 + h * 128 + 2 * lane; const unsigned gg = *(const unsigned*)(Om + g);
        *(unsigned*)(Hb + g) = pk2(o0 * rstd * onw[h * 128 + 2 * lane] * bflo(gg), o1 * rstd * onw[h * 128 + 2 * lane + 1] * bfhi(gg)); }
}

__device__ __forceinline__ void small_unit_resid(LAS unsigned char* lds, const bf16* A, const bf16* Bt, int K, int R0, int C0, const float* basep, float* X, bf16* Xb, float* ssq) {
    const int tid = threadIdx.x, lane = tid & 63, w = __builtin_amdgcn_readfirstlane(tid >> 6), fr = lane & 15, fq = lane >> 4;
    const int kw = K >> 3;
    const bf16* ap = A + (size_t)(R0 + fr) * K + w * kw + 8 * fq;
    const bf16* bp = Bt + (size_t)(C0 + fr) * K + w * kw + 8 * fq;
    const size_t rs16 = (size_t)16 * K;
    f32x4 acc[4][4];
#pragma unroll
    for (int i = 0; i < 4; ++i)
#pragma unroll
        for (int j = 0; j < 4; ++j) acc[i][j] = (f32x4){0.f, 0.f, 0.f, 0.f};
    bf16x8 a0[4], b0[4], a1[4], b1[4];
#pragma unroll
    for (int i = 0; i < 4; ++i) { a0[i] = *(const bf16x8*)(ap + i * rs16); b0[i] = *(const bf16x8*)(bp + i * rs16); }
    for (int ks = 0; ks < kw; ks += 64) {
#pragma unroll
        for (int i = 0; i < 4; ++i) { a1[i] = *(const bf16x8*)(ap + i * rs16 + ks + 32); b1[i] = *(const bf16x8*)(bp + i * rs16 + ks + 32); }
#pragma unroll
        for (int i = 0; i < 4; ++i)
#pragma unroll
            for (int j = 0; j < 4; ++j) acc[i][j] = MFMA16(b0[j], a0[i], acc[i][j]);
        if (ks + 64 < kw) {
#pragma unroll
            for (int i = 0; i < 4; ++i) { a0[i] = *(const bf16x8*)(ap + i * rs16 + ks + 64); b0[i] = *(const bf16x8*)(bp + i * rs16 + ks + 64); }
        }
#pragma unroll
        for (int i = 0; i < 4; ++i)
#pragma unroll
            for (int j = 0; j < 4; ++j) acc[i][j] = MFMA16(b1[j], a1[i], acc[i][j]);
    }
    __syncthreads();
#pragma unroll
    for (int i = 0; i < 4; ++i)
#pragma unroll
        for (int j = 0; j < 4; ++j) LDSV(f32x4, w * 16384 + (16 * i + fr) * 256 + (((4 * j + fq) ^ fr) << 4)) = acc[i][j];
    __syncthreads();
    { const int row = tid >> 3, cg = tid & 7; f32x4 x0 = (f32x4){0.f, 0.f, 0.f, 0.f}, x1 = x0;
#pragma unroll
        for (int g = 0; g < 8; ++g) { x0 += LDSV(f32x4, g * 16384 + row * 256 + (((2 * cg) ^ (row & 15)) << 4)); x1 += LDSV(f32x4, g * 16384 + row * 256 + (((2 * cg + 1) ^ (row & 15)) << 4)); }
        const size_t off = (size_t)(R0 + row) * 1024 + C0 + 8 * cg;
        const f32x4 v0 = *(const f32x4*)(basep + off) + x0, v1 = *(const f32x4*)(basep + off + 4) + x1;
        *(f32x4*)(X + off) = v0; *(f32x4*)(X + off + 4) = v1;
        *(v4u*)(Xb + off) = (v4u){pk2(v0[0], v0[1]), pk2(v0[2], v0[3]), pk2(v1[0], v1[1]), pk2(v1[2], v1[3])};
        float sq = (v0[0] * v0[0] + v0[1] * v0[1]) + (v0[2] * v0[2] + v0[3] * v0[3]) + (v1[0] * v1[0] + v1[1] * v1[1]) + (v1[2] * v1[2] + v1[3] * v1[3]);
        sq += __shfl_xor(sq, 1); sq += __shfl_xor(sq, 2); sq += __shfl_xor(sq, 4);
        if (cg == 0) atomicAdd(ssq + R0 + row, sq); }
}
struct Args { const float* in[19]; float* out; unsigned char* ws; int ph_lo, ph_hi, li, pad; };
#ifndef PG8_SP2
#define PG8_SP2 true
#endif
#ifndef PG8_ALIGN
#define PG8_ALIGN true
#endif
__global__ void __launch_bounds__(NWAVES * 64, 2) trunk_fwd(Args args) {
    extern __shared__ __attribute__((aligned(16))) unsigned char lds_raw[];
    LAS unsigned char* lds = (LAS unsigned char*)lds_raw;
    volatile LAS unsigned* MISC = (volatile LAS unsigned*)(lds + MISC_OFF);
    const int tid = threadIdx.x, lane = tid & 63, wave = __builtin_amdgcn_readfirstlane(tid >> 6);
    const int G = gridDim.x, bx = blockIdx.x;
    unsigned char* ws = args.ws; float* out = args.out;
    gu32* ctl = (gu32*)(ws + WS_CTL);
    float* SS = (float*)(ws + WS_SS); float* LB = (float*)(ws + WS_LB);
    bf16* Win0 = (bf16*)(ws + WS_WIN0); bf16* Wout0 = (bf16*)(ws + WS_WOUT0); bf16* Wup0 = (bf16*)(ws + WS_WUP0); bf16* Wdn0 = (bf16*)(ws + WS_WDN0);
    bf16* Win1 = (bf16*)(ws + WS_WIN1); bf16* Wout1 = (bf16*)(ws + WS_WOUT1); bf16* Wup1 = (bf16*)(ws + WS_WUP1); bf16* Wdn1 = (bf16*)(ws + WS_WDN1);
    bf16* Xb = (bf16*)(ws + WS_XB); bf16* U = (bf16*)(ws + WS_ACT);
    bf16* Qb = (bf16*)(ws + WS_Q); bf16* LFb = (bf16*)(ws + WS_LF); bf16* Vb = (bf16*)(ws + WS_V); bf16* Gb = (bf16*)(ws + WS_G);
    bf16* Qm = (bf16*)(ws + WS_QM); bf16* Km = (bf16*)(ws + WS_KM); bf16* Vm = (bf16*)(ws + WS_VM); bf16* Om = (bf16*)(ws + WS_OM); float* GTg = (float*)(ws + WS_GT);
    float* X = out + OUT_Y;
    for (int u = tid; u < (LDS_BYTES - LDSCTL_OFF) / 4; u += NWAVES * 64) ((LAS unsigned*)(lds + LDSCTL_OFF))[u] = 0u;
    __syncthreads();
    XcdBarrier bar; bar.bar = (unsigned*)(ctl + CW_BAR); bar.x = 0; bar.st = nullptr;
    if (MK_N_LAUNCHES == 1) bar = xcd_barrier_post((unsigned*)(ctl + CW_BAR), MISC + 8);
    const int lo = args.ph_lo, hi = args.ph_hi;
#define IN(k) (lo <= (k) && (k) < hi)
#define SEAM(k) do { if (IN(k) && IN((k) + 1)) xcd_barrier(bar); } while (0)

    if (IN(0)) {
        LAS float* scr = (LAS float*)(lds + wave * 16384);
        const int gw = bx * NWAVES + wave, NGW = G * NWAVES;
        constexpr int I0 = 16 * 128, I1 = 16 * 32, I2 = 16 * 128, I3 = 64 * 32, I4 = 16 * 97, I5 = I1, I6 = I2, I7 = I3, NITEMS = I0 + I1 + I2 + I3 + I4 + I5 + I6 + I7;
        for (int it = gw; it < NITEMS; it += NGW) {
            int r = it;
            if (r < I0) { p0_transpose_item(args.in[8], 1024, 4096, args.in[6], Win0, scr, r, lane); continue; } r -= I0;
            if (r < I1) { p0_transpose_item(args.in[11], 1024, 1024, nullptr, Wout0, scr, r, lane); continue; } r -= I1;
            if (r < I2) { p0_transpose_item(args.in[16], 1024, 4096, args.in[7], Wup0, scr, r, lane); continue; } r -= I2;
            if (r < I3) { p0_transpose_item(args.in[17], 4096, 1024, nullptr, Wdn0, scr, r, lane); continue; } r -= I3;
            if (r < I4) { p0_transpose_item(args.in[12], 1024, NIN1, args.in[6] + 1024, Win1, scr, r, lane); continue; } r -= I4;
            if (r < I5) { p0_transpose_item(args.in[15], 1024, 1024, nullptr, Wout1, scr, r, lane); continue; } r -= I5;
            if (r < I6) { p0_transpose_item(args.in[16] + (size_t)1024 * 4096, 1024, 4096, args.in[7] + 1024, Wup1, scr, r, lane); continue; } r -= I6;
            p0_transpose_item(args.in[17] + (size_t)4096 * 1024, 4096, 1024, nullptr, Wdn1, scr, r, lane);
        }
        for (int m = gw; m < MROWS; m += NGW) {
            const float* xr = m < MP ? args.in[0] + (size_t)m * 1024 : args.in[1] + (size_t)(m - MP) * 1024;
            f32x4 v[4]; float s = 0.f;
#pragma unroll
            for (int j = 0; j < 4; ++j) { v[j] = *((const f32x4*)xr + lane + 64 * j); s += (v[j][0] * v[j][0] + v[j][1] * v[j][1]) + (v[j][2] * v[j][2] + v[j][3] * v[j][3]); }
            s = wave_sum(s); if (lane == 0) SS[m] = s;
#pragma unroll
            for (int j = 0; j < 4; ++j) *((v2u*)(Xb + (size_t)m * 1024) + lane + 64 * j) = (v2u){pk2(v[j][0], v[j][1]), pk2(v[j][2], v[j][3])};
        }
        if (bx == 0) for (int d = tid; d < 1024; d += NWAVES * 64) { const float l0 = args.in[9][d], l1 = args.in[9][1024 + d], l2 = args.in[9][2048 + d]; const float mx = fmaxf(l0, fmaxf(l1, l2));
            const float e0 = expf(l0 - mx), e1 = expf(l1 - mx), e2 = expf(l2 - mx); LB[d] = e0 / (e0 + e1 + e2); }
    }
    SEAM(0);
    if (IN(1)) { pg8::Gemm g{Xb, Win0, MP, 4096, 1024}; pg8::StaticOrder S; S.init(MP, 4096, G, bx);
        pg8::EpiHgrnIn E{Qb, LFb, Vb, Gb, SS, LB};
        pg8::gemm_phase_x<pg8::EpiHgrnIn, pg8::StaticOrder>(lds, g, MP, S, E); }
    SEAM(1);
    if (IN(2)) {
        const int npb = G > 64 ? 64 : G;
#ifdef PROBE_DUP_REC
        if (bx < npb) for (int it = bx; it < 64; it += npb) hgrn_prompt_item(lds, it >> 3, it & 7, Qb, LFb, Vb, Gb, Xb, args.in[10], out + OUT_SP);
#endif
        if (bx < npb) for (int it = bx; it < 64; it += npb) hgrn_prompt_item(lds, it >> 3, it & 7, Qb, LFb, Vb, Gb, Qb, args.in[10], out + OUT_SP);
        const int first = G > 64 ? 64 : 0, nsb = G - first;
        if (bx >= first) for (int it = bx - first; it < 1024; it += nsb) hgrn_sample_item(lds, it >> 3, it & 7, Qb, LFb, Vb, Gb, Qb, args.in[10], args.in[2], out + OUT_SS);
    }
    SEAM(2);
    if (IN(3)) { pg8::Gemm g{Qb, Wout0, MP, 1024, 1024}; pg8::StaticOrder S; S.init(MP, 1024, G, bx);
        pg8::EpiResid E{args.in[0], args.in[1], X, Xb, SS + MROWS};
        pg8::gemm_phase_x<pg8::EpiResid, pg8::StaticOrder>(lds, g, MP, S, E); }
    SEAM(3);
    if (IN(4)) { pg8::Gemm g{Xb, Wup0, MP, 4096, 1024}; pg8::StaticOrder S; S.init(MP, 4096, G, bx);
        pg8::EpiUp E{U, SS + MROWS};
        pg8::gemm_phase_x<pg8::EpiUp, pg8::StaticOrder>(lds, g, MP, S, E); }
    SEAM(4);
    if (IN(5)) { pg8::Gemm g{U, Wdn0, MP, 1024, 4096}; pg8::StaticOrder S; S.init(MP, 1024, G, bx);
        pg8::EpiResid E{X, X + (size_t)MP * 1024, X, Xb, SS + 2 * MROWS};
        pg8::gemm_phase_x<pg8::EpiResid, pg8::StaticOrder>(lds, g, MP, S, E); }
    SEAM(5);
    if (IN(6)) { pg8::Gemm g{Xb, Win1, MP, NIN1P, 1024}; pg8::StaticOrder S; S.init(MP, NIN1P, G, bx);
        pg8::EpiMlstmIn E{Qm, Km, Vm, Om, GTg, SS + 2 * MROWS, args.in[13]};
        pg8::gemm_phase_x<pg8::EpiMlstmIn, pg8::StaticOrder>(lds, g, MP, S, E); }
    SEAM(6);
    if (IN(7)) {
        const int npb = G > 64 ? 64 : G;
#ifdef PROBE_DUP_REC
        if (bx < npb) for (int it = bx; it < 64; it += npb) mlstm_prompt_item(lds, it >> 3, it & 7, Qm, Km, Vm, Om, GTg, Xb, args.in[14], out + OUT_CP, out + OUT_NP, out + OUT_MP);
#endif
        if (bx < npb) for (int it = bx; it < 64; it += npb) mlstm_prompt_item(lds, it >> 3, it & 7, Qm, Km, Vm, Om, GTg, Vm, args.in[14], out + OUT_CP, out + OUT_NP, out + OUT_MP);
        const int first = G > 64 ? 64 : 0, nsb = G - first;
        if (bx >= first) for (int it = bx - first; it < 1024; it += nsb) mlstm_sample_item(lds, it >> 3, it & 7, Qm, Km, Vm, Om, GTg, Vm, args.in[14], args.in[3], args.in[4], args.in[5], out + OUT_CS, out + OUT_NS, out + OUT_MS);
    }
    SEAM(7);
    if (IN(8)) { pg8::Gemm g{Vm, Wout1, MP, 1024, 1024}; pg8::StaticOrder S; S.init(MP, 1024, G, bx);
        pg8::EpiResid E{X, X + (size_t)MP * 1024, X, Xb, SS + 3 * MROWS};
        pg8::gemm_phase_x<pg8::EpiResid, pg8::StaticOrder>(lds, g, MP, S, E); }
    SEAM(8);
    if (IN(9)) { pg8::Gemm g{Xb, Wup1, MP, 4096, 1024}; pg8::StaticOrder S; S.init(MP, 4096, G, bx);
        pg8::EpiUp E{U, SS + 3 * MROWS};
        pg8::gemm_phase_x<pg8::EpiUp, pg8::StaticOrder>(lds, g, MP, S, E); }
    SEAM(9);
    if (IN(10)) { pg8::Gemm g{U, Wdn1, MP, 1024, 4096}; pg8::StaticOrder S; S.init(MP, 1024, G, bx);
        pg8::EpiResid E{X, X + (size_t)MP * 1024, X, Xb, SS + 4 * MROWS};
        pg8::gemm_phase_x<pg8::EpiResid, pg8::StaticOrder>(lds, g, MP, S, E); }
    SEAM(10);
    if (IN(11)) {
        const int gw = bx * NWAVES + wave, NGW = G * NWAVES; const float* wf = args.in[18];
        f32x4 wv[4];
#pragma unroll
        for (int j = 0; j < 4; ++j) wv[j] = *((const f32x4*)wf + lane + 64 * j);
        for (int m = gw; m < MROWS; m += NGW) { const float rs = rsqrtf(SS[4 * MROWS + m] * (1.0f / 1024.0f) + 1e-6f); f32x4* xr = (f32x4*)(X + (size_t)m * 1024);
#pragma unroll
            for (int j = 0; j < 4; ++j) xr[lane + 64 * j] = xr[lane + 64 * j] * rs * wv[j]; }
    }
#undef IN
#undef SEAM
}

extern "C" void kernel_launch(void* const* d_in, const int* in_sizes, int n_in, void* d_out, int out_size, void* d_ws, size_t ws_size, hipStream_t stream) {
    static int grid = 0;
    if (grid == 0) {
        if (n_in != 19 || out_size != (int)OUT_END || ws_size < WS_END) { fprintf(stderr, "kernel_launch: unexpected shapes: n_in %d out %d ws %zu\n", n_in, out_size, ws_size); grid = -1; return; }
        int dev = 0, cus = 0, per_cu = 0;
        if (hipGetDevice(&dev) != hipSuccess || hipDeviceGetAttribute(&cus, hipDeviceAttributeMultiprocessorCount, dev) != hipSuccess) { grid = -1; return; }
        if (hipFuncSetAttribute((const void*)trunk_fwd, hipFuncAttributeMaxDynamicSharedMemorySize, LDS_BYTES) != hipSuccess) { fprintf(stderr, "kernel_launch: hipFuncSetAttribute failed\n"); grid = -1; return; }
        if (hipOccupancyMaxActiveBlocksPerMultiprocessor(&per_cu, (const void*)trunk_fwd, NWAVES * 64, LDS_BYTES) != hipSuccess || per_cu < 1) { fprintf(stderr, "kernel_launch: occupancy query says %d blocks per CU\n", per_cu); grid = -1; return; }
        (void)hipGetLastError();
        grid = cus;
    }
    if (grid < 0) return;
    (void)hipMemsetAsync((char*)d_ws + WS_CTL, 0, CTL_ZERO_BYTES, stream);
    Args a{};
    for (int i = 0; i < 19; ++i) a.in[i] = (const float*)d_in[i];
    a.out = (float*)d_out; a.ws = (unsigned char*)d_ws;
#if MK_N_LAUNCHES == 1
    a.ph_lo = 0; a.ph_hi = N_PHASES; a.li = 0;
    hipLaunchKernelGGL(trunk_fwd, dim3(grid), dim3(NWAVES * 64), LDS_BYTES, stream, a);
#else
    for (int li = 0; li < N_PHASES; ++li) { a.ph_lo = li; a.ph_hi = li + 1; a.li = li; hipLaunchKernelGGL(trunk_fwd, dim3(grid), dim3(NWAVES * 64), LDS_BYTES, stream, a); }
#endif
}
```

Measured before the change: 1.440 ms.

## Split prompt recurrences into four sequence segments with a state-only pre-pass

The prompt HGRN2 and mLSTM recurrences were previously run as 64 sequential 32-chunk items on 64 blocks, while the remaining blocks handled sample items. They are now split into four 512-token segments. A first phase computes the end-of-segment states for segments 0-2, with zero initial state, in state-only mode, alongside most sample items. A second phase runs all 256 segment items with outputs, each rebuilding its initial state from the earlier segment states by scaling with the stored decay or stabiliser factors. This shortens the serial critical path of the prompt recurrence at the cost of two extra grid seams, some recomputation, scratch traffic, and an unused EpiDummy epilogue.

```diff
diff --git a/kernel.hip b/kernel.hip
--- a/kernel.hip
+++ b/kernel.hip
@@ -212,6 +212,25 @@
     }
 };
 
+struct EpiDummy {
+    static constexpr bool PERM = true, AFTER_DRAIN = false;
+    bf16_t* O;
+    __device__ __forceinline__ void operator()(const f32x4 (&acc)[2][2][4][2], const Unit& u, int wr, int wc, int fr, int fq) const {
+        const int row0 = u.pm * BM + wr * 64 + fr, c0 = u.pn * BM + wc * 32 + 8 * fq;
+#pragma unroll
+        for (int ai = 0; ai < 2; ++ai)
+#pragma unroll
+            for (int m = 0; m < 4; ++m) { bf16_t* rowp = O + (size_t)(row0 + ai * HALF + m * 16) * 1024 + c0;
+#pragma unroll
+                for (int bj = 0; bj < 2; ++bj) { u32x4 w; w.x = pkbf(acc[ai][bj][m][0][0], acc[ai][bj][m][0][1]); w.y = pkbf(acc[ai][bj][m][0][2], acc[ai][bj][m][0][3]); w.z = pkbf(acc[ai][bj][m][1][0], acc[ai][bj][m][1][1]); w.w = pkbf(acc[ai][bj][m][1][2], acc[ai][bj][m][1][3]);
+                    *(u32x4*)(rowp + bj * HALF) = w; } }
+    }
+    __device__ __forceinline__ void extra(const f32x4 (&accE)[2], const Unit& u, int wr, int wc, int fr, int fq) const {
+        const int row = XROW0 + 16 * u.pm + fr, c0 = u.pn * BM + wr * HALF + wc * 32 + 8 * fq;
+        u32x4 w; w.x = pkbf(accE[0][0], accE[0][1]); w.y = pkbf(accE[0][2], accE[0][3]); w.z = pkbf(accE[1][0], accE[1][1]); w.w = pkbf(accE[1][2], accE[1][3]);
+        *(u32x4*)(O + (size_t)row * 1024 + c0) = w;
+    }
+};
 struct EpiResid {
     static constexpr bool PERM = false, AFTER_DRAIN = false;
     const float* base0; const float* base1; float* X; bf16_t* Xb; float* ssq;
@@ -467,7 +486,7 @@
 #ifndef MK_N_LAUNCHES
 #define MK_N_LAUNCHES 1
 #endif
-constexpr int N_PHASES = 12;
+constexpr int N_PHASES = 14;
 constexpr int MROWS = 17408, MP = 16384, DM = 1024, DFF = 4096, NIN1 = 3088, NIN1P = 3328;
 constexpr size_t MiB = 1u << 20;
 constexpr size_t WS_CTL = 0, CTL_ZERO_BYTES = 1 * MiB;
@@ -594,25 +613,38 @@
 constexpr int QP = 0, KP = QP + 64 * 272, KPPT = KP + 64 * 272, VT = KPPT + 128 * 144, AM = VT + 128 * 144, ST = AM + 64 * 144, GT = ST + 128 * 272, DEC = GT + 8 * 128 * 4, NP = DEC + 512, END = NP + 512;
 static_assert(END <= RING_BYTES, "hgrn LDS");
 }
-__device__ __forceinline__ void hgrn_prompt_item(LAS unsigned char* lds, int b, int h, const bf16* Qb, const bf16* LFb, const bf16* Vb, const bf16* Gb, bf16* Ob, const float* onw, float* S_out) {
+template <bool STATE_ONLY>
+__device__ __forceinline__ void hgrn_seg_item(LAS unsigned char* lds, int b, int h, int g, const bf16* Qb, const bf16* LFb, const bf16* Vb, const bf16* Gb, bf16* Ob, const float* onw, float* Escr, float* Dscr, float* S_out) {
     using namespace hg;
+    constexpr int NCH = 8;
     const int tid = threadIdx.x, lane = tid & 63, w = __builtin_amdgcn_readfirstlane(tid >> 6), fr = lane & 15, fq = lane >> 4;
     const int tb = w & 3, wh = w >> 2;
-    const size_t rowb = (size_t)b * 2048;
+    const size_t rowb = (size_t)b * 2048 + (size_t)g * 512;
     const int colp = h * 128 + 2 * lane;
-    __syncthreads();
-    for (int i = tid; i < 128 * 272 / 4; i += 512) LDSV(unsigned, ST + 4 * i) = 0u;
+    const int item0 = (b * 8 + h) * 4;
     __syncthreads();
     f32x4 sacc[8];
 #pragma unroll
     for (int j = 0; j < 8; ++j) sacc[j] = (f32x4){0.f, 0.f, 0.f, 0.f};
+    if (!STATE_ONLY && g > 0) {
+#pragma unroll
+        for (int j = 0; j < 8; ++j) sacc[j] = *(const f32x4*)(Escr + ((size_t)item0 * 16384) + ((w * 8 + j) * 64 + lane) * 4);
+        for (int gg = 1; gg < g; ++gg) { const f32x4 dec = *(const f32x4*)(Dscr + (item0 + gg) * 128 + 16 * w + 4 * fq);
+#pragma unroll
+            for (int j = 0; j < 8; ++j) sacc[j] = sacc[j] * dec + *(const f32x4*)(Escr + ((size_t)(item0 + gg) * 16384) + ((w * 8 + j) * 64 + lane) * 4); }
+#pragma unroll
+        for (int j = 0; j < 8; ++j) LDSV(v2u, ST + (j * 16 + fr) * 272 + (16 * w + 4 * fq) * 2) = (v2u){pk2(sacc[j][0], sacc[j][1]), pk2(sacc[j][2], sacc[j][3])};
+    } else if (!STATE_ONLY) {
+        for (int i = tid; i < 128 * 272 / 4; i += 512) LDSV(unsigned, ST + 4 * i) = 0u;
+    }
+    __syncthreads();
     f32x4 wn[4];
 #pragma unroll
     for (int j = 0; j < 4; ++j) wn[j] = *(const f32x4*)(onw + h * 128 + (4 * wh + j) * 16 + 4 * fq);
-    unsigned rq[8], rl[8], rv[8];
-#pragma unroll
-    for (int i = 0; i < 8; ++i) { const size_t e = (rowb + 8 * w + i) * 1024 + colp; rq[i] = *(const unsigned*)(Qb + e); rl[i] = *(const unsigned*)(LFb + e); rv[i] = *(const unsigned*)(Vb + e); }
-    for (int c = 0; c < 32; ++c) {
+    unsigned rq[8], rl[8], rv[8]; float bp0 = 0.f, bp1 = 0.f;
+#pragma unroll
+    for (int i = 0; i < 8; ++i) { const size_t e = (rowb + 8 * w + i) * 1024 + colp; if (!STATE_ONLY) rq[i] = *(const unsigned*)(Qb + e); rl[i] = *(const unsigned*)(LFb + e); rv[i] = *(const unsigned*)(Vb + e); }
+    for (int c = 0; c < NCH; ++c) {
         float c0[8], c1[8]; { float a0 = 0.f, a1 = 0.f;
 #pragma unroll
             for (int i = 0; i < 8; ++i) { a0 += hlo(rl[i]); a1 += hhi(rl[i]); c0[i] = a0; c1[i] = a1; }
@@ -620,16 +652,18 @@
         BAR_LDS();
         float pre0 = 0.f, pre1 = 0.f, tot0 = 0.f, tot1 = 0.f;
 #pragma unroll
-        for (int g = 0; g < 8; ++g) { const f32x2 x = LDSV(f32x2, GT + (g * 128 + 2 * lane) * 4); tot0 += x.x; tot1 += x.y; if (g < w) { pre0 += x.x; pre1 += x.y; } }
+        for (int gi = 0; gi < 8; ++gi) { const f32x2 x = LDSV(f32x2, GT + (gi * 128 + 2 * lane) * 4); tot0 += x.x; tot1 += x.y; if (gi < w) { pre0 += x.x; pre1 += x.y; } }
         if (w == 0) LDSV(f32x2, DEC + 2 * lane * 4) = (f32x2){__expf(tot0), __expf(tot1)};
+        bp0 += tot0; bp1 += tot1;
         { unsigned kk0[4], kk1[4], vv0[4], vv1[4]; float pk0 = 0.f, pk1 = 0.f;
 #pragma unroll
             for (int i = 0; i < 8; ++i) {
                 const float b0 = pre0 + c0[i], b1 = pre1 + c1[i];
                 const float k0 = 1.0f - __expf(hlo(rl[i])), k1 = 1.0f - __expf(hhi(rl[i]));
-                const float e0 = __expf(b0), e1 = __expf(b1), n0 = __expf(-b0), n1 = __expf(-b1), l0 = __expf(tot0 - b0), l1 = __expf(tot1 - b1);
-                LDSV(unsigned, QP + (8 * w + i) * 272 + 4 * lane) = pk2(bflo(rq[i]) * e0, bfhi(rq[i]) * e1);
-                LDSV(unsigned, KP + (8 * w + i) * 272 + 4 * lane) = pk2(k0 * n0, k1 * n1);
+                const float l0 = __expf(tot0 - b0), l1 = __expf(tot1 - b1);
+                if (!STATE_ONLY) { const float e0 = __expf(b0), e1 = __expf(b1), n0 = __expf(-b0), n1 = __expf(-b1);
+                    LDSV(unsigned, QP + (8 * w + i) * 272 + 4 * lane) = pk2(bflo(rq[i]) * e0, bfhi(rq[i]) * e1);
+                    LDSV(unsigned, KP + (8 * w + i) * 272 + 4 * lane) = pk2(k0 * n0, k1 * n1); }
                 const float x0 = k0 * l0, x1 = k1 * l1;
                 if (i & 1) { kk0[i >> 1] = pk2(pk0, x0); kk1[i >> 1] = pk2(pk1, x1); vv0[i >> 1] = (rv[i - 1] & 0xffffu) | (rv[i] << 16); vv1[i >> 1] = (rv[i - 1] >> 16) | (rv[i] & 0xffff0000u); }
                 else { pk0 = x0; pk1 = x1; }
@@ -640,13 +674,17 @@
             LDSV(v4u, VT + (2 * lane + 1) * 144 + 16 * w) = (v4u){vv1[0], vv1[1], vv1[2], vv1[3]}; }
         const size_t orow = (rowb + (size_t)c * 64 + tb * 16 + fr) * 1024 + h * 128 + 4 * fq;
         v2u rg[4];
-#pragma unroll
-        for (int j = 0; j < 4; ++j) rg[j] = *(const v2u*)(Gb + orow + (4 * wh + j) * 16);
-        if (c + 1 < 32) {
-#pragma unroll
-            for (int i = 0; i < 8; ++i) { const size_t e = (rowb + (size_t)(c + 1) * 64 + 8 * w + i) * 1024 + colp; rq[i] = *(const unsigned*)(Qb + e); rl[i] = *(const unsigned*)(LFb + e); rv[i] = *(const unsigned*)(Vb + e); }
+        if (!STATE_ONLY) {
+#pragma unroll
+            for (int j = 0; j < 4; ++j) rg[j] = *(const v2u*)(Gb + orow + (4 * wh + j) * 16);
+        }
+        if (c + 1 < NCH) {
+#pragma unroll
+            for (int i = 0; i < 8; ++i) { const size_t e = (rowb + (size_t)(c + 1) * 64 + 8 * w + i) * 1024 + colp; if (!STATE_ONLY) rq[i] = *(const unsigned*)(Qb + e); rl[i] = *(const unsigned*)(LFb + e); rv[i] = *(const unsigned*)(Vb + e); }
         }
         BAR_LDS();
+        f32x4 oacc[4];
+        if (!STATE_ONLY) {
 #pragma unroll
         for (int j = 0; j < 2; ++j) { const int sb = 2 * wh + j; f32x4 a = (f32x4){0.f, 0.f, 0.f, 0.f};
             if (sb <= tb) {
@@ -658,7 +696,6 @@
             }
             LDSV(v2u, AM + (tb * 16 + fr) * 144 + (sb * 16 + 4 * fq) * 2) = (v2u){pk2(a[0], a[1]), pk2(a[2], a[3])}; }
         BAR_LDS();
-        f32x4 oacc[4];
         { bf16x8 bA[2], bQ[4];
 #pragma unroll
             for (int kk = 0; kk < 2; ++kk) bA[kk] = LDSF(AM + (tb * 16 + fr) * 144 + kk * 64 + fq * 16);
@@ -676,6 +713,7 @@
             for (int j = 0; j < 4; ++j) ss += (oacc[j][0] * oacc[j][0] + oacc[j][1] * oacc[j][1]) + (oacc[j][2] * oacc[j][2] + oacc[j][3] * oacc[j][3]);
             ss += __shfl_xor(ss, 16); ss += __shfl_xor(ss, 32);
             if (fq == 0) LDSV(float, NP + ((tb * 16 + fr) * 2 + wh) * 4) = ss; }
+        }
         { const f32x4 dec = LDSV(f32x4, DEC + (16 * w + 4 * fq) * 4); bf16x8 aK[2];
 #pragma unroll
             for (int kk = 0; kk < 2; ++kk) aK[kk] = LDSF(KPPT + (16 * w + fr) * 144 + kk * 64 + fq * 16);
@@ -685,18 +723,26 @@
                 for (int kk = 0; kk < 2; ++kk) a = MFMA16(aK[kk], LDSF(VT + (j * 16 + fr) * 144 + kk * 64 + fq * 16), a);
                 sacc[j] = a; } }
         BAR_LDS();
+        if (!STATE_ONLY) {
         { const f32x2 p = LDSV(f32x2, NP + (tb * 16 + fr) * 8); const float rstd = rsqrtf((p.x + p.y) * (1.0f / 128.0f) + 1e-6f);
 #pragma unroll
             for (int j = 0; j < 4; ++j) { const f32x4 o = oacc[j] * rstd * wn[j];
                 *(v2u*)(Ob + orow + (4 * wh + j) * 16) = (v2u){pk2(o[0] * bflo(rg[j].x), o[1] * bfhi(rg[j].x)), pk2(o[2] * bflo(rg[j].y), o[3] * bfhi(rg[j].y))}; } }
 #pragma unroll
         for (int j = 0; j < 8; ++j) LDSV(v2u, ST + (j * 16 + fr) * 272 + (16 * w + 4 * fq) * 2) = (v2u){pk2(sacc[j][0], sacc[j][1]), pk2(sacc[j][2], sacc[j][3])};
-    }
-    float* so = S_out + (size_t)(b * 8 + h) * 128 * 128;
-#pragma unroll
-    for (int j = 0; j < 8; ++j)
-#pragma unroll
-        for (int r = 0; r < 4; ++r) so[(size_t)(16 * w + 4 * fq + r) * 128 + j * 16 + fr] = sacc[j][r];
+        }
+    }
+    if (STATE_ONLY) {
+#pragma unroll
+        for (int j = 0; j < 8; ++j) *(f32x4*)(Escr + ((size_t)(item0 + g) * 16384) + ((w * 8 + j) * 64 + lane) * 4) = sacc[j];
+        if (w == 0) *(f32x2*)(Dscr + (item0 + g) * 128 + 2 * lane) = (f32x2){__expf(bp0), __expf(bp1)};
+    } else if (g == 3) {
+        float* so = S_out + (size_t)(b * 8 + h) * 128 * 128;
+#pragma unroll
+        for (int j = 0; j < 8; ++j)
+#pragma unroll
+            for (int r = 0; r < 4; ++r) so[(size_t)(16 * w + 4 * fq + r) * 128 + j * 16 + fr] = sacc[j][r];
+    }
 }
 __device__ __forceinline__ void hgrn_sample_item(LAS unsigned char* lds, int b, int h, const bf16* Qb, const bf16* LFb, const bf16* Vb, const bf16* Gb, bf16* Ob, const float* onw, const float* S_in, float* S_out) {
     constexpr int FKQ = 0, VS = 16384, RED = 20480;
@@ -732,29 +778,45 @@
 constexpr int Q = 0, K = Q + 64 * 144, KWT = K + 64 * 144, AM = KWT + 64 * 144, VTE = AM + 64 * 144, CTE = VTE + 144 * 144, AS = CTE + 144 * 144, MT = AS + 256, WI = MT + 256, EM = WI + 256, WS = EM + 256, DEN = WS + 256, SC = DEN + 256, NP = SC + 16, END = NP + 512;
 static_assert(END <= RING_BYTES, "mlstm LDS");
 }
-__device__ __forceinline__ void mlstm_prompt_item(LAS unsigned char* lds, int b, int h, const bf16* Qm, const bf16* Km, const bf16* Vm, const bf16* Om, const float* GTg, bf16* Hb, const float* onw, float* C_out, float* n_out, float* m_out) {
+template <bool STATE_ONLY>
+__device__ __forceinline__ void mlstm_seg_item(LAS unsigned char* lds, int b, int h, int g, const bf16* Qm, const bf16* Km, const bf16* Vm, const bf16* Om, const float* GTg, bf16* Hb, const float* onw,
+                                               float* Escr, float* Mscr, float* C_out, float* n_out, float* m_out) {
     using namespace ml;
+    constexpr int NCH = 8;
     const int tid = threadIdx.x, lane = tid & 63, w = __builtin_amdgcn_readfirstlane(tid >> 6), fr = lane & 15, fq = lane >> 4;
     const int tb = w & 3, wh = w >> 2;
-    const size_t rowb = (size_t)b * 2048;
+    const size_t rowb = (size_t)b * 2048 + (size_t)g * 512;
     const int dp = tid & 31, tg4 = tid >> 5;
+    const int item0 = (b * 8 + h) * 4;
     __syncthreads();
     for (int i = tid; i < 144 * 144 / 4; i += 512) { LDSV(unsigned, CTE + 4 * i) = 0u; const int row = (4 * i) / 144; LDSV(unsigned, VTE + 4 * i) = row == 128 ? 0x3f803f80u : 0u; }
     __syncthreads();
     f32x4 cacc[5];
 #pragma unroll
     for (int j = 0; j < 5; ++j) cacc[j] = (f32x4){0.f, 0.f, 0.f, 0.f};
+    float m_prev = (STATE_ONLY && g > 0) ? -INFINITY : 0.f, btot = 0.f;
+    if (!STATE_ONLY && g > 0) {
+#pragma unroll
+        for (int j = 0; j < 5; ++j) cacc[j] = *(const f32x4*)(Escr + (size_t)item0 * 10240 + ((w * 5 + j) * 64 + lane) * 4);
+        m_prev = Mscr[item0 * 2];
+        for (int gg = 1; gg < g; ++gg) { const float mE = Mscr[(item0 + gg) * 2], Bt = Mscr[(item0 + gg) * 2 + 1]; const float mn = fmaxf(m_prev + Bt, mE), f1 = __expf(m_prev + Bt - mn), f2 = __expf(mE - mn);
+#pragma unroll
+            for (int j = 0; j < 5; ++j) cacc[j] = cacc[j] * f1 + *(const f32x4*)(Escr + (size_t)(item0 + gg) * 10240 + ((w * 5 + j) * 64 + lane) * 4) * f2;
+            m_prev = mn; }
+#pragma unroll
+        for (int j = 0; j < 5; ++j) { if (j == 4 && wh != 0) break; const int dvb = j == 4 ? 8 : 4 * wh + j;
+            LDSV(v2u, CTE + (dvb * 16 + fr) * 144 + (16 * tb + 4 * fq) * 2) = (v2u){pk2(cacc[j][0], cacc[j][1]), pk2(cacc[j][2], cacc[j][3])}; }
+    }
     f32x4 wn[4];
 #pragma unroll
     for (int j = 0; j < 4; ++j) wn[j] = *(const f32x4*)(onw + h * 128 + (4 * wh + j) * 16 + 4 * fq);
-    float m_prev = 0.f;
     unsigned rq[4], rk[4], rv[8]; float gli = 0.f, glf = 0.f;
 #pragma unroll
-    for (int i = 0; i < 4; ++i) { const size_t e = (rowb + 4 * tg4 + i) * 512 + h * 64 + 2 * dp; rq[i] = *(const unsigned*)(Qm + e); rk[i] = *(const unsigned*)(Km + e); }
+    for (int i = 0; i < 4; ++i) { const size_t e = (rowb + 4 * tg4 + i) * 512 + h * 64 + 2 * dp; if (!STATE_ONLY) rq[i] = *(const unsigned*)(Qm + e); rk[i] = *(const unsigned*)(Km + e); }
 #pragma unroll
     for (int i = 0; i < 8; ++i) rv[i] = *(const unsigned*)(Vm + (rowb + 8 * w + i) * 1024 + h * 128 + 2 * lane);
     if (w == 0) { gli = GTg[(rowb + lane) * 16 + h]; glf = GTg[(rowb + lane) * 16 + 8 + h]; }
-    for (int c = 0; c < 32; ++c) {
+    for (int c = 0; c < NCH; ++c) {
         if (w == 0) {
             float bs = glf;
 #pragma unroll
@@ -764,29 +826,35 @@
             for (int o = 1; o < 64; o <<= 1) { const float x = __shfl_up(pm, o); if (lane >= o) pm = fmaxf(pm, x); }
             const float Mt = fmaxf(m_prev, pm), M63 = __shfl(Mt, 63), b63 = __shfl(bs, 63);
             LDSV(float, AS + 4 * lane) = a; LDSV(float, MT + 4 * lane) = Mt; LDSV(float, WI + 4 * lane) = __expf(m_prev - Mt); LDSV(float, EM + 4 * lane) = __expf(-(bs + Mt)); LDSV(float, WS + 4 * lane) = __expf(a - M63);
-            if (lane == 0) { LDSV(float, SC) = __expf(m_prev - M63); LDSV(float, SC + 4) = b63 + M63; }
-        }
-#pragma unroll
-        for (int i = 0; i < 4; ++i) { LDSV(unsigned, Q + (4 * tg4 + i) * 144 + 4 * dp) = rq[i]; LDSV(unsigned, K + (4 * tg4 + i) * 144 + 4 * dp) = rk[i]; }
+            if (lane == 0) { LDSV(float, SC) = __expf(m_prev - M63); LDSV(float, SC + 4) = b63 + M63; LDSV(float, SC + 8) = b63; }
+        }
+        if (!STATE_ONLY) {
+#pragma unroll
+            for (int i = 0; i < 4; ++i) { LDSV(unsigned, Q + (4 * tg4 + i) * 144 + 4 * dp) = rq[i]; LDSV(unsigned, K + (4 * tg4 + i) * 144 + 4 * dp) = rk[i]; }
+        }
         LDSV(v4u, VTE + (2 * lane) * 144 + 16 * w) = (v4u){(rv[0] & 0xffffu) | (rv[1] << 16), (rv[2] & 0xffffu) | (rv[3] << 16), (rv[4] & 0xffffu) | (rv[5] << 16), (rv[6] & 0xffffu) | (rv[7] << 16)};
         LDSV(v4u, VTE + (2 * lane + 1) * 144 + 16 * w) = (v4u){(rv[0] >> 16) | (rv[1] & 0xffff0000u), (rv[2] >> 16) | (rv[3] & 0xffff0000u), (rv[4] >> 16) | (rv[5] & 0xffff0000u), (rv[6] >> 16) | (rv[7] & 0xffff0000u)};
         BAR_LDS();
         { const f32x4 ws = LDSV(f32x4, WS + 16 * tg4);
             LDSV(v2u, KWT + (2 * dp) * 144 + 8 * tg4) = (v2u){pk2(bflo(rk[0]) * ws[0], bflo(rk[1]) * ws[1]), pk2(bflo(rk[2]) * ws[2], bflo(rk[3]) * ws[3])};
             LDSV(v2u, KWT + (2 * dp + 1) * 144 + 8 * tg4) = (v2u){pk2(bfhi(rk[0]) * ws[0], bfhi(rk[1]) * ws[1]), pk2(bfhi(rk[2]) * ws[2], bfhi(rk[3]) * ws[3])}; }
-        const float wc = LDSV(float, SC), m_next = LDSV(float, SC + 4);
+        const float wc = LDSV(float, SC), m_next = LDSV(float, SC + 4); btot += LDSV(float, SC + 8);
         const size_t orow = (rowb + (size_t)c * 64 + tb * 16 + fr) * 1024 + h * 128 + 4 * fq;
         v2u rg[4];
-#pragma unroll
-        for (int j = 0; j < 4; ++j) rg[j] = *(const v2u*)(Om + orow + (4 * wh + j) * 16);
-        if (c + 1 < 32) { const size_t r1 = rowb + (size_t)(c + 1) * 64;
-#pragma unroll
-            for (int i = 0; i < 4; ++i) { const size_t e = (r1 + 4 * tg4 + i) * 512 + h * 64 + 2 * dp; rq[i] = *(const unsigned*)(Qm + e); rk[i] = *(const unsigned*)(Km + e); }
+        if (!STATE_ONLY) {
+#pragma unroll
+            for (int j = 0; j < 4; ++j) rg[j] = *(const v2u*)(Om + orow + (4 * wh + j) * 16);
+        }
+        if (c + 1 < NCH) { const size_t r1 = rowb + (size_t)(c + 1) * 64;
+#pragma unroll
+            for (int i = 0; i < 4; ++i) { const size_t e = (r1 + 4 * tg4 + i) * 512 + h * 64 + 2 * dp; if (!STATE_ONLY) rq[i] = *(const unsigned*)(Qm + e); rk[i] = *(const unsigned*)(Km + e); }
 #pragma unroll
             for (int i = 0; i < 8; ++i) rv[i] = *(const unsigned*)(Vm + (r1 + 8 * w + i) * 1024 + h * 128 + 2 * lane);
             if (w == 0) { gli = GTg[(r1 + lane) * 16 + h]; glf = GTg[(r1 + lane) * 16 + 8 + h]; }
         }
         BAR_LDS();
+        f32x4 num[5];
+        if (!STATE_ONLY) {
         { const float Mt = LDSV(float, MT + (tb * 16 + fr) * 4);
 #pragma unroll
             for (int j = 0; j < 2; ++j) { const int sb = 2 * wh + j; f32x4 a = (f32x4){0.f, 0.f, 0.f, 0.f};
@@ -799,7 +867,6 @@
                 }
                 LDSV(v2u, AM + (tb * 16 + fr) * 144 + (sb * 16 + 4 * fq) * 2) = (v2u){pk2(a[0], a[1]), pk2(a[2], a[3])}; } }
         BAR_LDS();
-        f32x4 num[5];
         { bf16x8 bA[2], bQ[2]; const float wi = LDSV(float, WI + (tb * 16 + fr) * 4);
 #pragma unroll
             for (int kk = 0; kk < 2; ++kk) { bA[kk] = LDSF(AM + (tb * 16 + fr) * 144 + kk * 64 + fq * 16); bQ[kk] = LDSF(Q + (tb * 16 + fr) * 144 + kk * 64 + fq * 16); }
@@ -809,6 +876,7 @@
                 for (int kk = 0; kk < 2; ++kk) { a1 = MFMA16(LDSF(VTE + (dvb * 16 + fr) * 144 + kk * 64 + fq * 16), bA[kk], a1); a2 = MFMA16(LDSF(CTE + (dvb * 16 + fr) * 144 + kk * 64 + fq * 16), bQ[kk], a2); }
                 num[j] = a1 + a2 * wi; }
             if (wh == 0 && fq == 0) LDSV(float, DEN + (tb * 16 + fr) * 4) = num[4][0]; }
+        }
         { bf16x8 aK[2];
 #pragma unroll
             for (int kk = 0; kk < 2; ++kk) aK[kk] = LDSF(KWT + (16 * tb + fr) * 144 + kk * 64 + fq * 16);
@@ -818,6 +886,7 @@
                 for (int kk = 0; kk < 2; ++kk) a = MFMA16(aK[kk], LDSF(VTE + (dvb * 16 + fr) * 144 + kk * 64 + fq * 16), a);
                 cacc[j] = a; } }
         BAR_LDS();
+        if (!STATE_ONLY) {
         { const float dn = fmaxf(fabsf(LDSV(float, DEN + (tb * 16 + fr) * 4)), LDSV(float, EM + (tb * 16 + fr) * 4)); const float inv = 1.0f / dn; float ss = 0.f;
 #pragma unroll
             for (int j = 0; j < 4; ++j) { num[j] = num[j] * inv; ss += (num[j][0] * num[j][0] + num[j][1] * num[j][1]) + (num[j][2] * num[j][2] + num[j][3] * num[j][3]); }
@@ -831,17 +900,24 @@
 #pragma unroll
         for (int j = 0; j < 5; ++j) { if (j == 4 && wh != 0) break; const int dvb = j == 4 ? 8 : 4 * wh + j;
             LDSV(v2u, CTE + (dvb * 16 + fr) * 144 + (16 * tb + 4 * fq) * 2) = (v2u){pk2(cacc[j][0], cacc[j][1]), pk2(cacc[j][2], cacc[j][3])}; }
+        }
         m_prev = m_next;
     }
-    float* co = C_out + (size_t)(b * 8 + h) * 64 * 128;
-#pragma unroll
-    for (int j = 0; j < 4; ++j)
-#pragma unroll
-        for (int r = 0; r < 4; ++r) co[(size_t)(16 * tb + 4 * fq + r) * 128 + (4 * wh + j) * 16 + fr] = cacc[j][r];
-    if (wh == 0 && fr == 0) {
-#pragma unroll
-        for (int r = 0; r < 4; ++r) n_out[(size_t)(b * 8 + h) * 64 + 16 * tb + 4 * fq + r] = cacc[4][r]; }
-    if (tid == 0) m_out[b * 8 + h] = m_prev;
+    if (STATE_ONLY) {
+#pragma unroll
+        for (int j = 0; j < 5; ++j) *(f32x4*)(Escr + (size_t)(item0 + g) * 10240 + ((w * 5 + j) * 64 + lane) * 4) = cacc[j];
+        if (tid == 0) { Mscr[(item0 + g) * 2] = m_prev; Mscr[(item0 + g) * 2 + 1] = btot; }
+    } else if (g == 3) {
+        float* co = C_out + (size_t)(b * 8 + h) * 64 * 128;
+#pragma unroll
+        for (int j = 0; j < 4; ++j)
+#pragma unroll
+            for (int r = 0; r < 4; ++r) co[(size_t)(16 * tb + 4 * fq + r) * 128 + (4 * wh + j) * 16 + fr] = cacc[j][r];
+        if (wh == 0 && fr == 0) {
+#pragma unroll
+            for (int r = 0; r < 4; ++r) n_out[(size_t)(b * 8 + h) * 64 + 16 * tb + 4 * fq + r] = cacc[4][r]; }
+        if (tid == 0) m_out[b * 8 + h] = m_prev;
+    }
 }
 __device__ __forceinline__ void mlstm_sample_item(LAS unsigned char* lds, int b, int h, const bf16* Qm, const bf16* Km, const bf16* Vm, const bf16* Om, const float* GTg, bf16* Hb, const float* onw,
                                                   const float* C_in, const float* n_in, const float* m_in, float* C_out, float* n_out, float* m_out) {
@@ -991,54 +1067,60 @@
         pg8::gemm_phase_x<pg8::EpiHgrnIn, pg8::StaticOrder>(lds, g, MP, S, E); }
     SEAM(1);
     if (IN(2)) {
-        const int npb = G > 64 ? 64 : G;
-#ifdef PROBE_DUP_REC
-        if (bx < npb) for (int it = bx; it < 64; it += npb) hgrn_prompt_item(lds, it >> 3, it & 7, Qb, LFb, Vb, Gb, Xb, args.in[10], out + OUT_SP);
-#endif
-        if (bx < npb) for (int it = bx; it < 64; it += npb) hgrn_prompt_item(lds, it >> 3, it & 7, Qb, LFb, Vb, Gb, Qb, args.in[10], out + OUT_SP);
-        const int first = G > 64 ? 64 : 0, nsb = G - first;
-        if (bx >= first) for (int it = bx - first; it < 1024; it += nsb) hgrn_sample_item(lds, it >> 3, it & 7, Qb, LFb, Vb, Gb, Qb, args.in[10], args.in[2], out + OUT_SS);
+        float* Escr = (float*)(ws + WS_XB); float* Dscr = (float*)(ws + WS_XB + 16 * MiB);
+        for (int it = bx; it < 192; it += G) hgrn_seg_item<true>(lds, (it / 3) >> 3, (it / 3) & 7, it % 3, Qb, LFb, Vb, Gb, Qb, args.in[10], Escr, Dscr, out + OUT_SP);
+        for (int it = bx; it < 768; it += G) hgrn_sample_item(lds, it >> 3, it & 7, Qb, LFb, Vb, Gb, Qb, args.in[10], args.in[2], out + OUT_SS);
+        if (G == 256) { if (bx >= 192) for (int it = 768 + (bx - 192) * 4; it < 772 + (bx - 192) * 4; ++it) hgrn_sample_item(lds, it >> 3, it & 7, Qb, LFb, Vb, Gb, Qb, args.in[10], args.in[2], out + OUT_SS); }
+        else for (int it = 768 + bx; it < 1024; it += G) hgrn_sample_item(lds, it >> 3, it & 7, Qb, LFb, Vb, Gb, Qb, args.in[10], args.in[2], out + OUT_SS);
     }
     SEAM(2);
-    if (IN(3)) { pg8::Gemm g{Qb, Wout0, MP, 1024, 1024}; pg8::StaticOrder S; S.init(MP, 1024, G, bx);
+    if (IN(3)) {
+        float* Escr = (float*)(ws + WS_XB); float* Dscr = (float*)(ws + WS_XB + 16 * MiB);
+        for (int it = bx; it < 256; it += G) hgrn_seg_item<false>(lds, it >> 5, (it >> 2) & 7, it & 3, Qb, LFb, Vb, Gb, Qb, args.in[10], Escr, Dscr, out + OUT_SP);
+    }
+    SEAM(3);
+    if (IN(4)) { pg8::Gemm g{Qb, Wout0, MP, 1024, 1024}; pg8::StaticOrder S; S.init(MP, 1024, G, bx);
         pg8::EpiResid E{args.in[0], args.in[1], X, Xb, SS + MROWS};
         pg8::gemm_phase_x<pg8::EpiResid, pg8::StaticOrder>(lds, g, MP, S, E); }
-    SEAM(3);
-    if (IN(4)) { pg8::Gemm g{Xb, Wup0, MP, 4096, 1024}; pg8::StaticOrder S; S.init(MP, 4096, G, bx);
+    SEAM(4);
+    if (IN(5)) { pg8::Gemm g{Xb, Wup0, MP, 4096, 1024}; pg8::StaticOrder S; S.init(MP, 4096, G, bx);
         pg8::EpiUp E{U, SS + MROWS};
         pg8::gemm_phase_x<pg8::EpiUp, pg8::StaticOrder>(lds, g, MP, S, E); }
-    SEAM(4);
-    if (IN(5)) { pg8::Gemm g{U, Wdn0, MP, 1024, 4096}; pg8::StaticOrder S; S.init(MP, 1024, G, bx);
+    SEAM(5);
+    if (IN(6)) { pg8::Gemm g{U, Wdn0, MP, 1024, 4096}; pg8::StaticOrder S; S.init(MP, 1024, G, bx);
         pg8::EpiResid E{X, X + (size_t)MP * 1024, X, Xb, SS + 2 * MROWS};
         pg8::gemm_phase_x<pg8::EpiResid, pg8::StaticOrder>(lds, g, MP, S, E); }
-    SEAM(5);
-    if (IN(6)) { pg8::Gemm g{Xb, Win1, MP, NIN1P, 1024}; pg8::StaticOrder S; S.init(MP, NIN1P, G, bx);
+    SEAM(6);
+    if (IN(7)) { pg8::Gemm g{Xb, Win1, MP, NIN1P, 1024}; pg8::StaticOrder S; S.init(MP, NIN1P, G, bx);
         pg8::EpiMlstmIn E{Qm, Km, Vm, Om, GTg, SS + 2 * MROWS, args.in[13]};
         pg8::gemm_phase_x<pg8::EpiMlstmIn, pg8::StaticOrder>(lds, g, MP, S, E); }
-    SEAM(6);
-    if (IN(7)) {
-        const int npb = G > 64 ? 64 : G;
-#ifdef PROBE_DUP_REC
-        if (bx < npb) for (int it = bx; it < 64; it += npb) mlstm_prompt_item(lds, it >> 3, it & 7, Qm, Km, Vm, Om, GTg, Xb, args.in[14], out + OUT_CP, out + OUT_NP, out + OUT_MP);
-#endif
-        if (bx < npb) for (int it = bx; it < 64; it += npb) mlstm_prompt_item(lds, it >> 3, it & 7, Qm, Km, Vm, Om, GTg, Vm, args.in[14], out + OUT_CP, out + OUT_NP, out + OUT_MP);
-        const int first = G > 64 ? 64 : 0, nsb = G - first;
-        if (bx >= first) for (int it = bx - first; it < 1024; it += nsb) mlstm_sample_item(lds, it >> 3, it & 7, Qm, Km, Vm, Om, GTg, Vm, args.in[14], args.in[3], args.in[4], args.in[5], out + OUT_CS, out + OUT_NS, out + OUT_MS);
-    }
     SEAM(7);
-    if (IN(8)) { pg8::Gemm g{Vm, Wout1, MP, 1024, 1024}; pg8::StaticOrder S; S.init(MP, 1024, G, bx);
+    if (IN(8)) {
+        float* Escr = (float*)(ws + WS_XB); float* Mscr = (float*)(ws + WS_XB + 16 * MiB);
+        for (int it = bx; it < 192; it += G) mlstm_seg_item<true>(lds, (it / 3) >> 3, (it / 3) & 7, it % 3, Qm, Km, Vm, Om, GTg, Vm, args.in[14], Escr, Mscr, out + OUT_CP, out + OUT_NP, out + OUT_MP);
+        for (int it = bx; it < 768; it += G) mlstm_sample_item(lds, it >> 3, it & 7, Qm, Km, Vm, Om, GTg, Vm, args.in[14], args.in[3], args.in[4], args.in[5], out + OUT_CS, out + OUT_NS, out + OUT_MS);
+        if (G == 256) { if (bx >= 192) for (int it = 768 + (bx - 192) * 4; it < 772 + (bx - 192) * 4; ++it) mlstm_sample_item(lds, it >> 3, it & 7, Qm, Km, Vm, Om, GTg, Vm, args.in[14], args.in[3], args.in[4], args.in[5], out + OUT_CS, out + OUT_NS, out + OUT_MS); }
+        else for (int it = 768 + bx; it < 1024; it += G) mlstm_sample_item(lds, it >> 3, it & 7, Qm, Km, Vm, Om, GTg, Vm, args.in[14], args.in[3], args.in[4], args.in[5], out + OUT_CS, out + OUT_NS, out + OUT_MS);
+    }
+    SEAM(8);
+    if (IN(9)) {
+        float* Escr = (float*)(ws + WS_XB); float* Mscr = (float*)(ws + WS_XB + 16 * MiB);
+        for (int it = bx; it < 256; it += G) mlstm_seg_item<false>(lds, it >> 5, (it >> 2) & 7, it & 3, Qm, Km, Vm, Om, GTg, Vm, args.in[14], Escr, Mscr, out + OUT_CP, out + OUT_NP, out + OUT_MP);
+    }
+    SEAM(9);
+    if (IN(10)) { pg8::Gemm g{Vm, Wout1, MP, 1024, 1024}; pg8::StaticOrder S; S.init(MP, 1024, G, bx);
         pg8::EpiResid E{X, X + (size_t)MP * 1024, X, Xb, SS + 3 * MROWS};
         pg8::gemm_phase_x<pg8::EpiResid, pg8::StaticOrder>(lds, g, MP, S, E); }
-    SEAM(8);
-    if (IN(9)) { pg8::Gemm g{Xb, Wup1, MP, 4096, 1024}; pg8::StaticOrder S; S.init(MP, 4096, G, bx);
+    SEAM(10);
+    if (IN(11)) { pg8::Gemm g{Xb, Wup1, MP, 4096, 1024}; pg8::StaticOrder S; S.init(MP, 4096, G, bx);
         pg8::EpiUp E{U, SS + 3 * MROWS};
         pg8::gemm_phase_x<pg8::EpiUp, pg8::StaticOrder>(lds, g, MP, S, E); }
-    SEAM(9);
-    if (IN(10)) { pg8::Gemm g{U, Wdn1, MP, 1024, 4096}; pg8::StaticOrder S; S.init(MP, 1024, G, bx);
+    SEAM(11);
+    if (IN(12)) { pg8::Gemm g{U, Wdn1, MP, 1024, 4096}; pg8::StaticOrder S; S.init(MP, 1024, G, bx);
         pg8::EpiResid E{X, X + (size_t)MP * 1024, X, Xb, SS + 4 * MROWS};
         pg8::gemm_phase_x<pg8::EpiResid, pg8::StaticOrder>(lds, g, MP, S, E); }
-    SEAM(10);
-    if (IN(11)) {
+    SEAM(12);
+    if (IN(13)) {
         const int gw = bx * NWAVES + wave, NGW = G * NWAVES; const float* wf = args.in[18];
         f32x4 wv[4];
 #pragma unroll
```

Result: faster. 1.320 ms (-8.3%).
